# Performance work log

Hardware: AMD Instinct MI355X
Metric: run time of the kernel (lower is better)

## Reference

```python
"""Hybrid diffusion / flow-matching backbone: DEPTH post-norm (DeepNorm) layers over latent tokens, with an
un-noised context prefix that passes through the same layer weights.

Inputs:  x (BATCH, SEQ, D_MODEL) noisy latent tokens on a GRID_W-wide grid (row = t // GRID_W, col = t % GRID_W);
         c (BATCH, D_MODEL) conditioning vector; ctx (BATCH, CTX_LEN, D_MODEL) context tokens;
         c_ctx (D_MODEL,) learned constant modulation vector for context tokens; per-layer weights stacked on a
         leading DEPTH axis.
Output:  latent stream (BATCH, SEQ, D_MODEL).
Each layer: adaLN-modulated parallel token mixers (chunked spatial-gating MLP, short gated conv, differential
attention with 2-D axial rotary, per-group 2-D Fourier mixing) merged by per-channel sigmoid gates and one output
projection; then an expert-choice SwiGLU mixture of experts. Residual: x <- LN(alpha * x + gate * sublayer).
"""
import math
import jax, jax.numpy as jnp
from jax import lax

D_MODEL = 1024
BATCH = 8
SEQ = 2048
DEPTH = 4

GRID_W = 64
CTX_LEN = 256
N_BRANCH = 4
CHUNK = 128
A_GROUPS = 4
A_GDIM = 64
A_WIDTH = A_GROUPS * A_GDIM
B_WIDTH = 256
CONV_W = 3
C_HEADS = 4
C_HDIM = 64
C_VDIM = 2 * C_HDIM
C_WIDTH = C_HEADS * C_VDIM
D_GROUPS = 4
D_GDIM = 64
D_WIDTH = D_GROUPS * D_GDIM
A_COLS = 2 * A_WIDTH
B_COLS = 3 * B_WIDTH
QK_COLS = C_HEADS * 2 * C_HDIM
V_COLS = C_HEADS * C_VDIM
IN_COLS = A_COLS + B_COLS + 2 * QK_COLS + V_COLS + D_WIDTH
SPLIT_AT = (A_COLS, A_COLS + B_COLS, A_COLS + B_COLS + QK_COLS, A_COLS + B_COLS + 2 * QK_COLS, A_COLS + B_COLS + 2 * QK_COLS + V_COLS)
N_EXPERTS = 16
CAP_FACTOR = 2
EXPERT_HIDDEN = 1024
Q_BLOCK = 128
ROPE_BASE = 10000.0
DN_ALPHA = (2 * DEPTH) ** 0.25
DN_BETA = (8 * DEPTH) ** -0.25
LN_EPS = 1e-5
RMS_EPS = 1e-5


def layer_norm(x, g=None, b=None):
    xf = x.astype(jnp.float32)
    mu = jnp.mean(xf, axis=-1, keepdims=True)
    var = jnp.mean(jnp.square(xf - mu), axis=-1, keepdims=True)
    y = (xf - mu) * lax.rsqrt(var + LN_EPS)
    if g is not None:
        y = y * g.astype(jnp.float32) + b.astype(jnp.float32)
    return y.astype(x.dtype)


def adaln_params(cond, w, b):
    m = jax.nn.silu(cond) @ w + b
    return jnp.split(m[..., None, :], 6, axis=-1)


def modulate(x, shift, scale):
    return layer_norm(x) * (1 + scale) + shift


def axial_rope_tables(n):
    rows = n // GRID_W
    t = jnp.arange(rows * GRID_W)
    row = (t // GRID_W).astype(jnp.float32)
    col = (t % GRID_W).astype(jnp.float32)
    half = C_HDIM // 2
    inv = ROPE_BASE ** (-jnp.arange(0, half, 2, dtype=jnp.float32) / half)
    ang = jnp.concatenate([row[:, None] * inv, col[:, None] * inv], axis=-1)
    return jnp.cos(ang), jnp.sin(ang)


def apply_rope(t, cos, sin):
    bsz, n, h, i, d = t.shape
    tp = t.astype(jnp.float32).reshape(bsz, n, h, i, d // 2, 2)
    cs = cos[None, :, None, None, :]
    sn = sin[None, :, None, None, :]
    x1, x2 = tp[..., 0], tp[..., 1]
    out = jnp.stack([x1 * cs - x2 * sn, x1 * sn + x2 * cs], axis=-1)
    return out.reshape(t.shape).astype(t.dtype)


def split_proj(z):
    za, zb, q, k, v, zd = jnp.split(z, SPLIT_AT, axis=-1)
    bsz, n = z.shape[:2]
    q = q.reshape(bsz, n, C_HEADS, 2, C_HDIM)
    k = k.reshape(bsz, n, C_HEADS, 2, C_HDIM)
    v = v.reshape(bsz, n, C_HEADS, C_VDIM)
    return za, zb, q, k, v, zd


def chunk_sgu(za, ln_g, ln_b, w_sp, b_sp):
    z = jax.nn.gelu(za)
    u, v = jnp.split(z, 2, axis=-1)
    v = layer_norm(v, ln_g, ln_b)
    bsz, n, _ = v.shape
    v = v.reshape(bsz, n // CHUNK, CHUNK, A_GROUPS, A_GDIM)
    mix = jnp.einsum('gpq,bcqgd->bcpgd', w_sp, v) + b_sp.T[:, :, None]
    return u * mix.reshape(bsz, n, A_WIDTH)


def short_conv_gate(zb, conv_w):
    gb, gc, xv = jnp.split(zb, 3, axis=-1)
    y = gc * xv
    yp = jnp.pad(y, ((0, 0), (1, 1), (0, 0)))
    conv = yp[:, :-2] * conv_w[0] + yp[:, 1:-1] * conv_w[1] + yp[:, 2:] * conv_w[2]
    return gb * conv


def fourier_mix(zd):
    bsz, n, _ = zd.shape
    zg = zd.astype(jnp.float32).reshape(bsz, n, D_GROUPS, D_GDIM)
    f = jnp.fft.fft2(zg, axes=(1, 3), norm='ortho')
    return jnp.real(f).astype(zd.dtype).reshape(bsz, n, D_WIDTH)


def diff_attention(q, k, v, lam):
    s = jnp.einsum('bqhid,bkhid->bhiqk', q.astype(jnp.float32), k.astype(jnp.float32)) * (C_HDIM ** -0.5)
    p = jax.nn.softmax(s, axis=-1)
    a = p[:, :, 0] - lam * p[:, :, 1]
    return jnp.einsum('bhqk,bkhe->bqhe', a, v.astype(jnp.float32)).astype(v.dtype)


def blocked_diff_attention(q, k, v, lam):
    bsz, n = q.shape[:2]
    nb = n // Q_BLOCK
    qb = jnp.moveaxis(q.reshape(bsz, nb, Q_BLOCK, C_HEADS, 2, C_HDIM), 1, 0)
    out = lax.map(lambda qq: diff_attention(qq, k, v, lam), qb)
    return jnp.moveaxis(out, 0, 1).reshape(bsz, n, C_HEADS, C_VDIM)


def diff_post(o, subln_g, lam_init):
    bsz, n = o.shape[:2]
    of = o.astype(jnp.float32)
    of = of * lax.rsqrt(jnp.mean(of * of, axis=-1, keepdims=True) + RMS_EPS) * subln_g.astype(jnp.float32) * (1.0 - lam_init)
    return of.astype(o.dtype).reshape(bsz, n, C_WIDTH)


def merged_mixers(h, za, zb, yc, zd, sgu_ln_g, sgu_ln_b, w_sp, b_sp, conv_w, w_gate, b_gate, w_pa, w_pb, w_pc, w_pd, w_o):
    ya = chunk_sgu(za, sgu_ln_g, sgu_ln_b, w_sp, b_sp)
    yb = short_conv_gate(zb, conv_w)
    yd = fourier_mix(zd)
    g = jax.nn.sigmoid(h @ w_gate + b_gate)
    ga, gb, gc, gd = jnp.split(g, N_BRANCH, axis=-1)
    m = ga * (ya @ w_pa) + gb * (yb @ w_pb) + gc * (yc @ w_pc) + gd * (yd @ w_pd)
    return m @ w_o


def expert_choice_moe(h, w_router, w_g, w_u, w_d):
    bsz, n, _ = h.shape
    cap = (CAP_FACTOR * n) // N_EXPERTS
    aff = jax.nn.softmax((h @ w_router).astype(jnp.float32), axis=-1)
    gate, idx = lax.top_k(jnp.swapaxes(aff, 1, 2), cap)
    bidx = jnp.arange(bsz)[:, None, None]
    xe = h[bidx, idx]
    hid = jax.nn.silu(jnp.einsum('becd,edf->becf', xe, w_g)) * jnp.einsum('becd,edf->becf', xe, w_u)
    ye = jnp.einsum('becf,efd->becd', hid, w_d) * gate[..., None].astype(h.dtype)
    return jnp.zeros_like(h).at[bidx, idx].add(ye)


def setup_inputs(seed: int = 0) -> dict:
    key = jax.random.key(seed)
    ks = iter(jax.random.split(key, 40))
    L, D, E, F = DEPTH, D_MODEL, N_EXPERTS, EXPERT_HIDDEN

    def nrm(shape, scale):
        return jax.random.normal(next(ks), shape, jnp.float32) * scale

    return {
        'x': nrm((BATCH, SEQ, D), 1.0),
        'c': nrm((BATCH, D), 1.0),
        'ctx': nrm((BATCH, CTX_LEN, D), 1.0),
        'c_ctx': nrm((D,), 1.0),
        'w_ada': nrm((L, D, 6 * D), 0.5 * D ** -0.5),
        'b_ada': nrm((L, 6 * D), 0.01),
        'w_in': nrm((L, D, IN_COLS), D ** -0.5),
        'w_gate': nrm((L, D, N_BRANCH * D), D ** -0.5),
        'b_gate': nrm((L, N_BRANCH * D), 0.01),
        'sgu_ln_g': 1.0 + nrm((L, A_WIDTH), 0.01),
        'sgu_ln_b': nrm((L, A_WIDTH), 0.01),
        'w_sp': nrm((L, A_GROUPS, CHUNK, CHUNK), CHUNK ** -0.5),
        'b_sp': 1.0 + nrm((L, A_GROUPS, CHUNK), 0.01),
        'conv_w': nrm((L, CONV_W, B_WIDTH), CONV_W ** -0.5),
        'lam_q1': nrm((L, C_HDIM), 0.1),
        'lam_k1': nrm((L, C_HDIM), 0.1),
        'lam_q2': nrm((L, C_HDIM), 0.1),
        'lam_k2': nrm((L, C_HDIM), 0.1),
        'subln_g': 1.0 + nrm((L, C_VDIM), 0.01),
        'w_pa': nrm((L, A_WIDTH, D), A_WIDTH ** -0.5),
        'w_pb': nrm((L, B_WIDTH, D), B_WIDTH ** -0.5),
        'w_pc': nrm((L, C_WIDTH, D), C_WIDTH ** -0.5),
        'w_pd': nrm((L, D_WIDTH, D), D_WIDTH ** -0.5),
        'w_o': nrm((L, D, D), DN_BETA * D ** -0.5),
        'ln1_g': 1.0 + nrm((L, D), 0.01),
        'ln1_b': nrm((L, D), 0.01),
        'w_router': nrm((L, D, E), D ** -0.5),
        'w_exp_gate': nrm((L, E, D, F), D ** -0.5),
        'w_exp_up': nrm((L, E, D, F), D ** -0.5),
        'w_exp_down': nrm((L, E, F, D), DN_BETA * F ** -0.5),
        'ln2_g': 1.0 + nrm((L, D), 0.01),
        'ln2_b': nrm((L, D), 0.01),
    }


def reference(x, c, ctx, c_ctx, w_ada, b_ada, w_in, w_gate, b_gate, sgu_ln_g, sgu_ln_b, w_sp, b_sp, conv_w, lam_q1, lam_k1, lam_q2, lam_k2, subln_g, w_pa, w_pb, w_pc, w_pd, w_o, ln1_g, ln1_b, w_router, w_exp_gate, w_exp_up, w_exp_down, ln2_g, ln2_b):
    xl, xc = x, ctx
    n = x.shape[1]
    cos, sin = axial_rope_tables(n)
    for l in range(DEPTH):
        last = l == DEPTH - 1
        lam_init = 0.8 - 0.6 * math.exp(-0.3 * l)
        lam = (jnp.exp(jnp.sum(lam_q1[l].astype(jnp.float32) * lam_k1[l].astype(jnp.float32)))
               - jnp.exp(jnp.sum(lam_q2[l].astype(jnp.float32) * lam_k2[l].astype(jnp.float32))) + lam_init)
        ada_l = adaln_params(c, w_ada[l], b_ada[l])
        ada_c = adaln_params(c_ctx, w_ada[l], b_ada[l])
        mix_w = (sgu_ln_g[l], sgu_ln_b[l], w_sp[l], b_sp[l], conv_w[l], w_gate[l], b_gate[l],
                 w_pa[l], w_pb[l], w_pc[l], w_pd[l], w_o[l])
        moe_w = (w_router[l], w_exp_gate[l], w_exp_up[l], w_exp_down[l])

        hl = modulate(xl, ada_l[0], ada_l[1])
        hc = modulate(xc, ada_c[0], ada_c[1])
        za, zb, q, k, v, zd = split_proj(hl @ w_in[l])
        zca, zcb, qc, kc, vc, zcd = split_proj(hc @ w_in[l])
        q = apply_rope(q, cos, sin)
        k = apply_rope(k, cos, sin)
        k_all = jnp.concatenate([kc, k], axis=1)
        v_all = jnp.concatenate([vc, v], axis=1)
        yc_l = diff_post(blocked_diff_attention(q, k_all, v_all, lam), subln_g[l], lam_init)
        mix_l = merged_mixers(hl, za, zb, yc_l, zd, *mix_w)
        xl = layer_norm(DN_ALPHA * xl + ada_l[2] * mix_l, ln1_g[l], ln1_b[l])

        if not last:
            yc_c = diff_post(diff_attention(qc, kc, vc, lam), subln_g[l], lam_init)
            mix_c = merged_mixers(hc, zca, zcb, yc_c, zcd, *mix_w)
            xc = layer_norm(DN_ALPHA * xc + ada_c[2] * mix_c, ln1_g[l], ln1_b[l])
            hc2 = modulate(xc, ada_c[3], ada_c[4])
            xc = layer_norm(DN_ALPHA * xc + ada_c[5] * expert_choice_moe(hc2, *moe_w), ln2_g[l], ln2_b[l])

        hl2 = modulate(xl, ada_l[3], ada_l[4])
        xl = layer_norm(DN_ALPHA * xl + ada_l[5] * expert_choice_moe(hl2, *moe_w), ln2_g[l], ln2_b[l])
    return xl
```

## Files before the change

### kernel.hip

```cpp
#include <hip/hip_runtime.h>
#include <cstdio>
#include <cstdint>

#ifndef MK_N_LAUNCHES
#define MK_N_LAUNCHES 1
#endif
#ifndef GEMM_FAST
#define GEMM_FAST 0
#endif

#define GAS __attribute__((address_space(1)))
#define LAS __attribute__((address_space(3)))
typedef unsigned short bf16;
typedef short bf16x8 __attribute__((ext_vector_type(8)));
typedef short s16x4 __attribute__((ext_vector_type(4)));
typedef float f32x4 __attribute__((ext_vector_type(4)));
typedef float f32x2 __attribute__((ext_vector_type(2)));
typedef float f32x16 __attribute__((ext_vector_type(16)));
typedef unsigned u32x4 __attribute__((ext_vector_type(4)));
typedef unsigned u32x2 __attribute__((ext_vector_type(2)));

constexpr int D = 1024, NB = 8, SEQ = 2048, CTXL = 256, NL = 4;
constexpr int RL = NB * SEQ, RC = NB * CTXL, R = RL + RC;
constexpr int ZC = 3328, YC = 1280, PC = 4096, M2C = 2048;
constexpr int NE = 16, CAPL = 256, CAPC = 32;
constexpr int HROWS = NE * NB * CAPL + NE * NB * CAPC;
constexpr float LN_EPS = 1e-5f, RMS_EPS = 1e-5f, DN_ALPHA = 1.6817928305074290f;

constexpr size_t MiB = 1u << 20;
constexpr size_t WS_CTL = 0, CTL_ZERO_BYTES = 1 * MiB;
constexpr size_t WS_ADA = 1 * MiB;
constexpr size_t WS_LAM = 2 * MiB;
constexpr size_t WS_ROPE = 3 * MiB;
constexpr size_t WS_FCTX = 4 * MiB;
constexpr size_t WS_AFF = 5 * MiB;
constexpr size_t WS_IDX = 7 * MiB;
constexpr size_t WS_GV = 7 * MiB + 512 * 1024;
constexpr size_t WS_INV = 8 * MiB;
constexpr size_t WS_FLAT = 10 * MiB;
constexpr size_t WS_ZT = 26 * MiB;
constexpr size_t WS_X = 44 * MiB;
constexpr size_t WS_HL = 116 * MiB;
constexpr size_t WS_Y = 152 * MiB;
constexpr size_t WS_R1 = 197 * MiB;
constexpr size_t WS_R2 = 314 * MiB;
constexpr size_t WS_W = 458 * MiB;
constexpr size_t WL_IN = 0, WL_G = 7 * MiB, WL_P = 15 * MiB, WL_O = 19 * MiB, WL_GU = 23 * MiB, WL_D = 87 * MiB, WL_STRIDE = 119 * MiB;
constexpr size_t WS_END = WS_W + 4 * WL_STRIDE;
constexpr int CW_BAR = 4096;

__device__ __forceinline__ unsigned cvt_pk_bf16(float lo, float hi) { unsigned r; asm volatile("v_cvt_pk_bf16_f32 %0, %1, %2" : "=v"(r) : "v"(lo), "v"(hi)); return r; }
__device__ __forceinline__ float bf2f(unsigned short b) { return __uint_as_float((unsigned)b << 16); }
__device__ __forceinline__ float bflo(unsigned w) { return __uint_as_float(w << 16); }
__device__ __forceinline__ float bfhi(unsigned w) { return __uint_as_float(w & 0xffff0000u); }
__device__ __forceinline__ unsigned short f2bf(float f) { return (unsigned short)(cvt_pk_bf16(f, 0.f) & 0xffffu); }
__device__ __forceinline__ float wave_sum(float v) {
#pragma unroll
    for (int o = 1; o < 64; o <<= 1) v += __shfl_xor(v, o);
    return v;
}
__device__ __forceinline__ int wave_sum_i(int v) {
#pragma unroll
    for (int o = 1; o < 64; o <<= 1) v += __shfl_xor(v, o);
    return v;
}
__device__ __forceinline__ float sigmoid_f(float x) { return __builtin_amdgcn_rcpf(1.f + __expf(-x)); }
__device__ __forceinline__ float gelu_tanh(float x) { const float y = 0.7978845608028654f * (x + 0.044715f * x * x * x); return x * sigmoid_f(2.f * y); }
#define LDS_WAIT() asm volatile("s_waitcnt lgkmcnt(0)" ::: "memory")
#define VM_WAIT() asm volatile("s_waitcnt vmcnt(0)" ::: "memory")

__device__ __forceinline__ int tid_opaque(int wv) { unsigned z = 0u; asm volatile("" : "+v"(z)); return wv * 64 + (int)__builtin_amdgcn_mbcnt_hi(~0u, __builtin_amdgcn_mbcnt_lo(~0u, z)); }
#define XB_TMO      128
#define XB_XCNT(j)  (256  + 64 * (j))
#define XB_XSUB(j)  (1280 + 64 * (j))
#define XB_XGEN(j)  (2304 + 64 * (j))
#define XB_TOP      3328
#define XB_TOPGEN   3392
#define XCD_BAR_WORDS 3456
#define XB_SPIN_CAP (1u << 22)
__device__ __forceinline__ unsigned xb_ld(unsigned* p)              { return __hip_atomic_load(p, __ATOMIC_RELAXED, __HIP_MEMORY_SCOPE_AGENT); }
__device__ __forceinline__ unsigned xb_add(unsigned* p, unsigned v) { return __hip_atomic_fetch_add(p, v, __ATOMIC_RELAXED, __HIP_MEMORY_SCOPE_AGENT); }
__device__ __forceinline__ unsigned xb_xcc_id() { return (unsigned)__builtin_amdgcn_s_getreg((3 << 11) | 20) & 0xFu; }
#define XB_SPIN(cond, bar) do { unsigned _sp = 0; while (cond) { __builtin_amdgcn_s_sleep(1); \
    if ((++_sp & 255u) == 0u) { if (xb_ld(&(bar)[XB_TMO])) break; if (_sp > XB_SPIN_CAP) { atomicAdd(&(bar)[XB_TMO], 1u); break; } } } } while (0)
struct XcdBarrier { unsigned* bar; unsigned x; volatile LAS unsigned* st; };
__device__ __forceinline__ XcdBarrier xcd_barrier_post(unsigned* bar, volatile LAS unsigned* st) {
    XcdBarrier b; b.bar = bar; b.x = xb_xcc_id(); b.st = st;
    if (threadIdx.x == 0) (void)xb_add(&bar[XB_XCNT(b.x)], 1u);
    return b;
}
__device__ __forceinline__ void xcd_barrier_complete(unsigned* bar, unsigned x, unsigned& nloc, unsigned& nx) {
    const unsigned G = gridDim.x * gridDim.y * gridDim.z;
    unsigned sum, cnt, mine, sp = 0u;
    for (;;) {
        sum = 0u; cnt = 0u; mine = 0u;
#pragma unroll
        for (unsigned j = 0; j < 16; ++j) { const unsigned c = xb_ld(&bar[XB_XCNT(j)]); sum += c; cnt += (c > 0u) ? 1u : 0u; mine = (j == x) ? c : mine; }
        if (sum == G) break;
        __builtin_amdgcn_s_sleep(1);
        if ((++sp & 255u) == 0u) { if (xb_ld(&bar[XB_TMO])) break; if (sp > XB_SPIN_CAP) { atomicAdd(&bar[XB_TMO], 1u); break; } }
    }
    nloc = mine > 0u ? mine : 1u; nx = cnt > 0u ? cnt : 1u;
}
__device__ __forceinline__ void xcd_barrier(const XcdBarrier& b, int wv) {
    asm volatile("s_waitcnt vmcnt(0)" ::: "memory");
    __syncthreads();
    if (tid_opaque(wv) == 0) {
        unsigned* bar = b.bar;
        __builtin_amdgcn_s_waitcnt(0);
        unsigned nloc = b.st[0], nx = b.st[1];
        if (nloc == 0u) { xcd_barrier_complete(bar, b.x, nloc, nx); b.st[0] = nloc; b.st[1] = nx; }
        const unsigned old = xb_add(&bar[XB_XSUB(b.x)], 1u);
        const unsigned gen = old / nloc;
        if (old + 1u == (gen + 1u) * nloc) {
            __builtin_amdgcn_fence(__ATOMIC_RELEASE, "agent");
            asm volatile("s_waitcnt vmcnt(0)" ::: "memory");
            const unsigned og = xb_add(&bar[XB_TOP], 1u);
            const unsigned tg = og / nx;
            if (og + 1u == (tg + 1u) * nx) xb_add(&bar[XB_TOPGEN], 1u);
            else XB_SPIN(xb_ld(&bar[XB_TOPGEN]) == tg, bar);
            __builtin_amdgcn_fence(__ATOMIC_ACQUIRE, "agent");
            xb_add(&bar[XB_XGEN(b.x)], 1u);
            asm volatile("s_waitcnt vmcnt(0)" ::: "memory");
        } else {
            XB_SPIN(xb_ld(&bar[XB_XGEN(b.x)]) == gen, bar);
            __builtin_amdgcn_fence(__ATOMIC_ACQUIRE, "agent");
            asm volatile("s_waitcnt vmcnt(0)" ::: "memory");
        }
    }
    __syncthreads();
}

struct Args { const float* in[32]; float* out; unsigned char* ws; int ph_lo, ph_hi; };
enum { I_X = 0, I_C, I_CTX, I_CCTX, I_WADA, I_BADA, I_WIN, I_WGATE, I_BGATE, I_SGUG, I_SGUB, I_WSP, I_BSP, I_CONVW, I_LQ1, I_LK1, I_LQ2, I_LK2, I_SUBLN,
       I_WPA, I_WPB, I_WPC, I_WPD, I_WO, I_LN1G, I_LN1B, I_WROUTER, I_WEG, I_WEU, I_WED, I_LN2G, I_LN2B };

__device__ __forceinline__ const Args& fresh_args() { auto p = (const __attribute__((address_space(4))) Args*)__builtin_amdgcn_kernarg_segment_ptr(); asm volatile("" : "+s"(p)); return *(const Args*)p; }
struct Unit { const bf16* A; const bf16* B; const int* gidx; int lda, ldb, K, pm, pn, aux; };
__device__ __forceinline__ int perm32(int rho) { const int n = rho >> 4, i = rho & 15; return 8 * (i >> 2) + 4 * n + (i & 3); }

template <class Epi, class Sched>
__device__ __forceinline__ void gemm_phase_simple(LAS unsigned char* lds, const Sched& S, const Epi& E, int wv) {
    const int tid = tid_opaque(wv), wid = __builtin_amdgcn_readfirstlane(tid >> 6), lane = tid & 63, wr = wid >> 2, wc = wid & 3, fr = lane & 15, fq = lane >> 4;
    Unit u;
    for (int i = 0; S.next(i, u); ++i) {
        f32x4 acc[2][2][4][2];
#pragma unroll
        for (int a = 0; a < 2; ++a)
#pragma unroll
            for (int b = 0; b < 2; ++b)
#pragma unroll
                for (int m = 0; m < 4; ++m)
#pragma unroll
                    for (int n = 0; n < 2; ++n) acc[a][b][m][n] = (f32x4){0.f, 0.f, 0.f, 0.f};
        unsigned ao[2][4], bo[2][2];
#pragma unroll
        for (int ai = 0; ai < 2; ++ai)
#pragma unroll
            for (int m = 0; m < 4; ++m) { const int r = ai * 128 + wr * 64 + m * 16 + fr; const unsigned gr = u.gidx ? (unsigned)u.gidx[r] : (unsigned)r; ao[ai][m] = gr * (unsigned)u.lda + fq * 8; }
#pragma unroll
        for (int bj = 0; bj < 2; ++bj)
#pragma unroll
            for (int n = 0; n < 2; ++n) { const int slot = n * 16 + fr; const int rr = Epi::PERM ? perm32(slot) : slot; bo[bj][n] = (unsigned)(bj * 128 + wc * 32 + rr) * (unsigned)u.ldb + fq * 8; }
        for (int k0 = 0; k0 < u.K; k0 += 64) {
#pragma unroll
            for (int ai = 0; ai < 2; ++ai) {
                bf16x8 At[4][2];
#pragma unroll
                for (int m = 0; m < 4; ++m)
#pragma unroll
                    for (int k = 0; k < 2; ++k) At[m][k] = *(const bf16x8*)(u.A + k0 + k * 32 + ao[ai][m]);
#pragma unroll
                for (int bj = 0; bj < 2; ++bj) {
                    bf16x8 Bf[2][2];
#pragma unroll
                    for (int n = 0; n < 2; ++n)
#pragma unroll
                        for (int k = 0; k < 2; ++k) Bf[n][k] = *(const bf16x8*)(u.B + k0 + k * 32 + bo[bj][n]);
#pragma unroll
                    for (int m = 0; m < 4; ++m)
#pragma unroll
                        for (int n = 0; n < 2; ++n)
#pragma unroll
                            for (int k = 0; k < 2; ++k) acc[ai][bj][m][n] = __builtin_amdgcn_mfma_f32_16x16x32_bf16(Bf[n][k], At[m][k], acc[ai][bj][m][n], 0, 0, 0);
                }
            }
        }
        E(acc, u, wr, wc, fr, fq);
    }
}


constexpr int HTB = 128 * 64 * 2, GATHER_OFF = 131072 + 1024;
__device__ __forceinline__ int lds_byte(int r, int c) { const int st = (r >> 4) * 2 + (c >> 5), rr = r & 15, cc = c & 31, ob = rr * 64 + cc * 2; return st * 1024 + (ob ^ (((ob >> 9) & 1) << 5)); }
__device__ __forceinline__ void stage_rc(int b, int& Rr, int& Cc) { const int st = b / 1024, sb = b % 1024, swz = sb ^ (((sb >> 9) & 1) << 5); Rr = (st >> 1) * 16 + swz / 64; Cc = (st & 1) * 32 + (swz % 64) / 2; }
template <class Epi, class Sched>
__device__ __forceinline__ void gemm_phase(LAS unsigned char* lds, const Sched& S, const Epi& E, int wv) {
    const int tid = tid_opaque(wv), wid = __builtin_amdgcn_readfirstlane(tid >> 6), lane = tid & 63, wr = wid >> 2, wc = wid & 3, fr = lane & 15, fq = lane >> 4;
    Unit cur, nxt; int ui = 0;
    if (!S.next(0, cur)) return;
    if (Sched::GATHER) {
        LAS int* gl = (LAS int*)(lds + GATHER_OFF);
        Unit t_;
        for (int i = 0; S.next(i, t_); ++i) if (tid < 256) gl[i * 256 + tid] = t_.gidx[tid];
        __syncthreads();
    }
    int sR[2], sC[2], sRb[2];
#pragma unroll
    for (int i = 0; i < 2; ++i) { int Rr, Cc; stage_rc(tid * 16 + i * 8192, Rr, Cc); sR[i] = Rr; sC[i] = Cc; sRb[i] = Epi::PERM ? ((Rr & ~31) + perm32(Rr & 31)) : Rr; }
    const unsigned ldsw = (unsigned)wid * 1024u;
    const int aoff = lds_byte(wr * 64 + fr, fq * 8), boff = lds_byte(wc * 32 + fr, fq * 8);
    unsigned vA[2][2], vB[2]; size_t hB;
#define G_OFFS(u_, ui_) do { _Pragma("unroll") for (int h_ = 0; h_ < 2; ++h_) _Pragma("unroll") for (int i_ = 0; i_ < 2; ++i_) { const int r_ = h_ * 128 + sR[i_]; \
        const unsigned gr_ = Sched::GATHER ? (unsigned)((LAS int*)(lds + GATHER_OFF))[(ui_) * 256 + r_] : (unsigned)r_; vA[h_][i_] = (gr_ * (unsigned)(u_).lda + (unsigned)sC[i_]) * 2u; } \
        _Pragma("unroll") for (int i_ = 0; i_ < 2; ++i_) vB[i_] = ((unsigned)sRb[i_] * (unsigned)(u_).ldb + (unsigned)sC[i_]) * 2u; hB = (size_t)(u_).ldb * 256; } while (0)
#define G_SA(b, h) (((b) * 2 + (h)) * HTB)
#define G_SB(b, h) ((4 + (b) * 2 + (h)) * HTB)
#define G_STAGE(bufoff, gbase, voff) do { _Pragma("unroll") for (int _i = 0; _i < 2; ++_i) \
        __builtin_amdgcn_global_load_lds((const unsigned*)((const char*)(gbase) + (voff)[_i]), (LAS unsigned*)(lds + (bufoff) + ldsw + _i * 8192), 16, 0, 0); } while (0)
#define G_LDA(dst, b, h) do { _Pragma("unroll") for (int m = 0; m < 4; ++m) _Pragma("unroll") for (int k = 0; k < 2; ++k) dst[m][k] = *(const LAS bf16x8*)(lds + G_SA(b, h) + aoff + m * 2048 + k * 1024); } while (0)
#define G_LDB(dst, b, h) do { _Pragma("unroll") for (int n = 0; n < 2; ++n) _Pragma("unroll") for (int k = 0; k < 2; ++k) dst[n][k] = *(const LAS bf16x8*)(lds + G_SB(b, h) + boff + n * 2048 + k * 1024); } while (0)
#define G_MMA(ai, bj, At_, Bt_) do { __builtin_amdgcn_s_setprio(1); _Pragma("unroll") for (int m = 0; m < 4; ++m) _Pragma("unroll") for (int n = 0; n < 2; ++n) _Pragma("unroll") for (int k = 0; k < 2; ++k) \
        acc[ai][bj][m][n] = __builtin_amdgcn_mfma_f32_16x16x32_bf16(Bt_[n][k], At_[m][k], acc[ai][bj][m][n], 0, 0, 0); __builtin_amdgcn_s_setprio(0); } while (0)
#define G_WAIT_V(n) asm volatile("s_waitcnt vmcnt(" #n ")" ::: "memory")
#define G_WAIT_L(n) asm volatile("s_waitcnt lgkmcnt(" #n ")" ::: "memory")
#define G_BAR __builtin_amdgcn_s_barrier()
#define G_SCHED __builtin_amdgcn_sched_barrier(0)
    f32x4 acc[2][2][4][2];
#pragma unroll
    for (int a = 0; a < 2; ++a)
#pragma unroll
        for (int b = 0; b < 2; ++b)
#pragma unroll
            for (int m = 0; m < 4; ++m)
#pragma unroll
                for (int n = 0; n < 2; ++n) acc[a][b][m][n] = (f32x4){0.f, 0.f, 0.f, 0.f};
    bf16x8 At[4][2], B0[2][2], B1[2][2];
    const char* cA = (const char*)cur.A; const char* cB = (const char*)cur.B;
    const size_t kstep = 128;
    G_OFFS(cur, 0);
    G_STAGE(G_SB(0, 0), cB, vB); G_STAGE(G_SB(0, 1), cB + hB, vB); G_STAGE(G_SA(0, 0), cA, vA[0]); G_STAGE(G_SA(0, 1), cA, vA[1]);
    if (wr == 1) G_BAR;
    G_WAIT_V(2); G_BAR;
    G_STAGE(G_SB(1, 0), cB + kstep, vB); G_STAGE(G_SA(1, 0), cA + kstep, vA[0]); G_STAGE(G_SB(1, 1), cB + hB + kstep, vB);
    G_WAIT_V(6); G_BAR;
    for (;;) {
        const bool has_next = S.next(ui + 1, nxt);
        const char* nA = has_next ? (const char*)nxt.A : cA; const char* nB = has_next ? (const char*)nxt.B : cB;
        const int nt = cur.K >> 6;
        for (int t = 0; t < nt; t += 2) {
            const bool last = (t == nt - 2);
            const char* a1 = cA + (size_t)(t + 1) * kstep;
            const char* a2 = last ? nA : cA + (size_t)(t + 2) * kstep; const char* b2 = last ? nB : cB + (size_t)(t + 2) * kstep;
            const char* a3 = a2 + kstep; const char* b3 = b2 + kstep;
            G_LDB(B0, 0, 0); G_LDB(B1, 0, 1); G_SCHED; G_LDA(At, 0, 0); G_STAGE(G_SA(1, 1), a1, vA[1]);
            if (last && has_next) G_OFFS(nxt, ui + 1);
            G_WAIT_V(8); G_WAIT_L(0); G_BAR; G_MMA(0, 0, At, B0); G_MMA(0, 1, At, B1); G_BAR; G_SCHED;
            G_LDA(At, 0, 1); G_STAGE(G_SB(0, 0), b2, vB); G_STAGE(G_SB(0, 1), b2 + hB, vB); G_STAGE(G_SA(0, 0), a2, vA[0]);
            G_WAIT_V(8); G_WAIT_L(0); G_BAR; G_MMA(1, 0, At, B0); G_MMA(1, 1, At, B1); G_BAR; G_SCHED;
            G_LDB(B0, 1, 0); G_LDB(B1, 1, 1); G_SCHED; G_LDA(At, 1, 0); G_STAGE(G_SA(0, 1), a2, vA[1]);
            G_WAIT_V(8); G_WAIT_L(0); G_BAR; G_MMA(0, 0, At, B0); G_MMA(0, 1, At, B1); G_BAR; G_SCHED;
            G_LDA(At, 1, 1); G_STAGE(G_SB(1, 0), b3, vB); G_STAGE(G_SB(1, 1), b3 + hB, vB); G_STAGE(G_SA(1, 0), a3, vA[0]);
            G_WAIT_V(8); G_WAIT_L(0); G_BAR; G_MMA(1, 0, At, B0); G_MMA(1, 1, At, B1); G_BAR; G_SCHED;
        }
        if (wr == 0) G_BAR;
        E(acc, cur, wr, wc, fr, fq);
        if (!has_next) break;
#pragma unroll
        for (int a = 0; a < 2; ++a)
#pragma unroll
            for (int b = 0; b < 2; ++b)
#pragma unroll
                for (int m = 0; m < 4; ++m)
#pragma unroll
                    for (int n = 0; n < 2; ++n) acc[a][b][m][n] = (f32x4){0.f, 0.f, 0.f, 0.f};
        cur = nxt; cA = nA; cB = nB; ++ui;
        if (wr == 1) G_BAR;
    }
    G_WAIT_V(0);
    G_BAR;
#undef G_OFFS
#undef G_SA
#undef G_SB
#undef G_STAGE
#undef G_LDA
#undef G_LDB
#undef G_MMA
#undef G_WAIT_V
#undef G_WAIT_L
#undef G_BAR
#undef G_SCHED
}

#define EPI_ROWS_BEGIN _Pragma("unroll") for (int ai = 0; ai < 2; ++ai) _Pragma("unroll") for (int m = 0; m < 4; ++m) { const int rl = ai * 128 + wr * 64 + m * 16 + fr;
#define EPI_ROWS_END }
__device__ __forceinline__ u32x4 pack8(const f32x4 a, const f32x4 b) { u32x4 w; w.x = cvt_pk_bf16(a[0], a[1]); w.y = cvt_pk_bf16(a[2], a[3]); w.z = cvt_pk_bf16(b[0], b[1]); w.w = cvt_pk_bf16(b[2], b[3]); return w; }
__device__ __forceinline__ void unpack8(const u32x4 w, float (&f)[8]) { f[0] = bflo(w.x); f[1] = bfhi(w.x); f[2] = bflo(w.y); f[3] = bfhi(w.y); f[4] = bflo(w.z); f[5] = bfhi(w.z); f[6] = bflo(w.w); f[7] = bfhi(w.w); }

struct EpiIn {
    static constexpr bool PERM = true;
    bf16* Z; bf16* ZT; const float* ropec; const float* ropes;
    __device__ __forceinline__ void operator()(const f32x4 (&acc)[2][2][4][2], const Unit& u, int wr, int wc, int fr, int fq) const {
        const int pn = u.pn; const bool lat = u.pm < 64;
        EPI_ROWS_BEGIN
            const int row = u.pm * 256 + rl;
#pragma unroll
            for (int bj = 0; bj < 2; ++bj) {
                const int col0 = pn * 256 + bj * 128 + wc * 32 + 8 * fq;
                f32x4 v0 = acc[ai][bj][m][0], v1 = acc[ai][bj][m][1];
                if (pn < 2) {
#pragma unroll
                    for (int j = 0; j < 4; ++j) { v0[j] = gelu_tanh(v0[j]); v1[j] = gelu_tanh(v1[j]); }
                } else if (pn >= 5 && pn <= 8 && lat) {
                    const int t = row & 2047, p0 = (col0 & 63) >> 1;
                    const f32x4 cs = *(const f32x4*)(ropec + t * 32 + p0), sn = *(const f32x4*)(ropes + t * 32 + p0);
                    const f32x4 a = v0, b = v1;
                    v0[0] = a[0] * cs[0] - a[1] * sn[0]; v0[1] = a[0] * sn[0] + a[1] * cs[0];
                    v0[2] = a[2] * cs[1] - a[3] * sn[1]; v0[3] = a[2] * sn[1] + a[3] * cs[1];
                    v1[0] = b[0] * cs[2] - b[1] * sn[2]; v1[1] = b[0] * sn[2] + b[1] * cs[2];
                    v1[2] = b[2] * cs[3] - b[3] * sn[3]; v1[3] = b[2] * sn[3] + b[3] * cs[3];
                }
                if (pn < 11) {
                    *(u32x4*)(Z + (size_t)row * ZC + col0) = pack8(v0, v1);
                } else {
                    const int cc = col0 - pn * 256;
#pragma unroll
                    for (int j = 0; j < 8; ++j) {
                        const float val = j < 4 ? v0[j & 3] : v1[j & 3];
                        size_t o;
                        if (lat) { const int b = row >> 11, n = row & 2047; o = ((size_t)(b * 256 + cc + j)) * 4096 + (pn == 12 ? 2048 : 0) + n; }
                        else { const int rc = row - RL, b = rc >> 8, n = rc & 255; o = (size_t)8 * 256 * 4096 + ((size_t)(b * 256 + cc + j)) * 512 + (pn == 12 ? 256 : 0) + n; }
                        ZT[o] = f2bf(val);
                    }
                }
            }
        EPI_ROWS_END
    }
};
struct EpiStoreBf16 {
    static constexpr bool PERM = true;
    bf16* O; int ldc;
    __device__ __forceinline__ void operator()(const f32x4 (&acc)[2][2][4][2], const Unit& u, int wr, int wc, int fr, int fq) const {
        EPI_ROWS_BEGIN
#pragma unroll
            for (int bj = 0; bj < 2; ++bj) { const int col0 = u.pn * 256 + bj * 128 + wc * 32 + 8 * fq;
                *(u32x4*)(O + (size_t)(u.aux + rl) * ldc + col0) = pack8(acc[ai][bj][m][0], acc[ai][bj][m][1]); }
        EPI_ROWS_END
    }
};
struct EpiGate {
    static constexpr bool PERM = true;
    const bf16* P; bf16* M2; const float* bgate;
    __device__ __forceinline__ void operator()(const f32x4 (&acc)[2][2][4][2], const Unit& u, int wr, int wc, int fr, int fq) const {
        const int p = u.pn >> 3, cb = (u.pn & 7) * 128 + wc * 32 + 8 * fq;
        float b0[8], b1[8];
        { const f32x4 x0 = *(const f32x4*)(bgate + (2 * p) * 1024 + cb), x1 = *(const f32x4*)(bgate + (2 * p) * 1024 + cb + 4), y0 = *(const f32x4*)(bgate + (2 * p + 1) * 1024 + cb), y1 = *(const f32x4*)(bgate + (2 * p + 1) * 1024 + cb + 4);
#pragma unroll
          for (int j = 0; j < 4; ++j) { b0[j] = x0[j]; b0[4 + j] = x1[j]; b1[j] = y0[j]; b1[4 + j] = y1[j]; } }
        EPI_ROWS_BEGIN
            const size_t row = (size_t)u.pm * 256 + rl;
            float p0[8], p1[8];
            unpack8(*(const u32x4*)(P + row * PC + (2 * p) * 1024 + cb), p0);
            unpack8(*(const u32x4*)(P + row * PC + (2 * p + 1) * 1024 + cb), p1);
            f32x4 o0, o1;
#pragma unroll
            for (int j = 0; j < 4; ++j) {
                o0[j] = sigmoid_f(acc[ai][0][m][0][j] + b0[j]) * p0[j] + sigmoid_f(acc[ai][1][m][0][j] + b1[j]) * p1[j];
                o1[j] = sigmoid_f(acc[ai][0][m][1][j] + b0[4 + j]) * p0[4 + j] + sigmoid_f(acc[ai][1][m][1][j] + b1[4 + j]) * p1[4 + j];
            }
            *(u32x4*)(M2 + row * M2C + p * 1024 + cb) = pack8(o0, o1);
        EPI_ROWS_END
    }
};
struct EpiF32 {
    static constexpr bool PERM = false;
    float* C; int ldc;
    __device__ __forceinline__ void operator()(const f32x4 (&acc)[2][2][4][2], const Unit& u, int wr, int wc, int fr, int fq) const {
        EPI_ROWS_BEGIN
            float* rowp = C + ((size_t)u.pm * 256 + rl) * ldc + u.pn * 256 + wc * 32 + 4 * fq;
#pragma unroll
            for (int bj = 0; bj < 2; ++bj)
#pragma unroll
                for (int n = 0; n < 2; ++n) *(f32x4*)(rowp + bj * 128 + n * 16) = acc[ai][bj][m][n];
        EPI_ROWS_END
    }
};
struct EpiSwiglu {
    static constexpr bool PERM = true;
    bf16* HID;
    __device__ __forceinline__ void operator()(const f32x4 (&acc)[2][2][4][2], const Unit& u, int wr, int wc, int fr, int fq) const {
        EPI_ROWS_BEGIN
            f32x4 o0, o1;
#pragma unroll
            for (int j = 0; j < 4; ++j) { const float g0 = acc[ai][0][m][0][j], g1 = acc[ai][0][m][1][j];
                o0[j] = g0 * sigmoid_f(g0) * acc[ai][1][m][0][j]; o1[j] = g1 * sigmoid_f(g1) * acc[ai][1][m][1][j]; }
            *(u32x4*)(HID + ((size_t)u.pm * 256 + rl) * 1024 + u.pn * 128 + wc * 32 + 8 * fq) = pack8(o0, o1);
        EPI_ROWS_END
    }
};
struct EpiDown {
    static constexpr bool PERM = true;
    bf16* YE; const float* GV;
    __device__ __forceinline__ void operator()(const f32x4 (&acc)[2][2][4][2], const Unit& u, int wr, int wc, int fr, int fq) const {
        EPI_ROWS_BEGIN
            const size_t row = (size_t)u.pm * 256 + rl; const float g = GV[row];
#pragma unroll
            for (int bj = 0; bj < 2; ++bj) *(u32x4*)(YE + row * 1024 + u.pn * 256 + bj * 128 + wc * 32 + 8 * fq) = pack8(acc[ai][bj][m][0] * g, acc[ai][bj][m][1] * g);
        EPI_ROWS_END
    }
};

struct SchedIn {
    static constexpr bool GATHER = false;
    const bf16* HL; const bf16* W; int G, c; bool last;
    __device__ __forceinline__ bool next(int i, Unit& u) const {
        const int idx = i * G + c; int pm, pn;
        if (!last) { if (idx >= 72 * 13) return false; pm = idx / 13; pn = idx % 13; }
        else { if (idx >= 64 * 13 + 32) return false; if (idx < 64 * 13) { pm = idx / 13; pn = idx % 13; } else { const int q = idx - 64 * 13; pm = 64 + (q >> 2); pn = 7 + (q & 3); } }
        u.A = HL + (size_t)pm * 256 * D; u.B = W + (size_t)pn * 256 * D; u.gidx = nullptr; u.lda = D; u.ldb = D; u.K = D; u.pm = pm; u.pn = pn; u.aux = 0; return true;
    }
};
struct SchedFourier {
    static constexpr bool GATHER = false;
    const bf16* FL; const bf16* FC; const bf16* ZT; int G, c; bool last;
    __device__ __forceinline__ bool next(int i, Unit& u) const {
        const int idx = i * G + c; if (idx >= (last ? 64 : 72)) return false;
        u.gidx = nullptr; u.pn = 4;
        if (idx < 64) { const int b = idx >> 3, pm = idx & 7; u.A = FL + (size_t)pm * 256 * 4096; u.B = ZT + (size_t)b * 256 * 4096; u.lda = 4096; u.ldb = 4096; u.K = 4096; u.pm = idx; u.aux = b * 2048 + pm * 256; }
        else { const int b = idx - 64; u.A = FC; u.B = ZT + (size_t)8 * 256 * 4096 + (size_t)b * 256 * 512; u.lda = 512; u.ldb = 512; u.K = 512; u.pm = idx; u.aux = RL + b * 256; }
        return true;
    }
};
struct SchedP {
    static constexpr bool GATHER = false;
    const bf16* Y; const bf16* W; int G, c, npan;
    __device__ __forceinline__ bool next(int i, Unit& u) const {
        const int idx = i * G + c; if (idx >= npan * 16) return false;
        const int pm = idx >> 4, q = idx & 15, br = q >> 2, pnl = q & 3;
        const int coff = br == 0 ? 0 : (br == 1 ? 256 : (br == 2 ? 512 : 1024));
        u.A = Y + (size_t)pm * 256 * YC + coff; u.B = W + ((size_t)br * 1024 + pnl * 256) * 512; u.gidx = nullptr; u.lda = YC; u.ldb = 512; u.K = br == 2 ? 512 : 256; u.pm = pm; u.pn = q; u.aux = pm * 256; return true;
    }
};
struct SchedGate {
    static constexpr bool GATHER = false;
    const bf16* HL; const bf16* W; int G, c, npan;
    __device__ __forceinline__ bool next(int i, Unit& u) const {
        const int idx = i * G + c; if (idx >= npan * 16) return false;
        const int pm = idx >> 4, tn = idx & 15;
        u.A = HL + (size_t)pm * 256 * D; u.B = W + (size_t)tn * 256 * D; u.gidx = nullptr; u.lda = D; u.ldb = D; u.K = D; u.pm = pm; u.pn = tn; u.aux = 0; return true;
    }
};
struct SchedWo {
    static constexpr bool GATHER = false;
    const bf16* M2; const bf16* W; int G, c, npan;
    __device__ __forceinline__ bool next(int i, Unit& u) const {
        const int idx = i * G + c; if (idx >= npan * 4) return false;
        const int pm = idx >> 2, pn = idx & 3;
        u.A = M2 + (size_t)pm * 256 * M2C; u.B = W + (size_t)pn * 256 * M2C; u.gidx = nullptr; u.lda = M2C; u.ldb = M2C; u.K = M2C; u.pm = pm; u.pn = pn; u.aux = 0; return true;
    }
};
struct SchedE1 {
    static constexpr bool GATHER = true;
    const bf16* HL; const bf16* W; const int* IDX; int G, c, npanel;
    __device__ __forceinline__ bool next(int i, Unit& u) const {
        const int idx = i * G + c; if (idx >= npanel * 8) return false;
        const int panel = idx >> 3, tn = idx & 7, e = panel < 128 ? (panel >> 3) : (panel - 128);
        u.A = HL; u.B = W + ((size_t)e * 2048 + tn * 256) * D; u.gidx = IDX + panel * 256; u.lda = D; u.ldb = D; u.K = D; u.pm = panel; u.pn = tn; u.aux = e; return true;
    }
};
struct SchedE2 {
    static constexpr bool GATHER = false;
    const bf16* HID; const bf16* W; int G, c, npanel;
    __device__ __forceinline__ bool next(int i, Unit& u) const {
        const int idx = i * G + c; if (idx >= npanel * 4) return false;
        const int panel = idx >> 2, pn = idx & 3, e = panel < 128 ? (panel >> 3) : (panel - 128);
        u.A = HID + (size_t)panel * 256 * 1024; u.B = W + ((size_t)e * 1024 + pn * 256) * 1024; u.gidx = nullptr; u.lda = 1024; u.ldb = 1024; u.K = 1024; u.pm = panel; u.pn = pn; u.aux = e; return true;
    }
};

constexpr int AT_SHM_V = 64 * 128 * 2, AT_SHM_K = 64 * 64 * 2;
#define KSWZ64(row, colB) ((row) * 128 + ((colB) ^ ((((row) >> 1) & 7) << 4)))
#define SBAR() __builtin_amdgcn_sched_barrier(0)
__device__ __forceinline__ int crow(int r, int hi) { return (r & 3) + 8 * (r >> 2) + 4 * hi; }
constexpr float AT_SCALE = 0.125f, AT_THR = 8.f;
__device__ __forceinline__ void partialSM(f32x16& p0, f32x16& p1, float& m_reg, float& mn, float& alpha) {
    constexpr float C = AT_SCALE * 1.4426950408889634f;
    float pmax = p0[0];
#pragma unroll
    for (int r = 1; r < 16; ++r) pmax = fmaxf(pmax, p0[r]);
#pragma unroll
    for (int r = 0; r < 16; ++r) pmax = fmaxf(pmax, p1[r]);
    { auto rr = __builtin_amdgcn_permlane32_swap(__float_as_uint(pmax), __float_as_uint(pmax), false, false);
      pmax = fmaxf(__uint_as_float(rr[0]), __uint_as_float(rr[1])); }
    if (__builtin_expect(__all(pmax - m_reg <= AT_THR / AT_SCALE), 1)) { mn = m_reg; alpha = 1.f; }
    else { mn = fmaxf(m_reg, pmax); alpha = __builtin_amdgcn_exp2f((m_reg - mn) * C); m_reg = mn; }
    const float mnC = -mn * C;
#pragma unroll
    for (int r = 0; r < 16; ++r) p0[r] = fmaf(p0[r], C, mnC);
#pragma unroll
    for (int r = 0; r < 16; ++r) p1[r] = fmaf(p1[r], C, mnC);
#pragma unroll
    for (int r = 0; r < 16; ++r) p0[r] = __builtin_amdgcn_exp2f(p0[r]);
}
__device__ __forceinline__ void finishSM(f32x16& p0, f32x16& p1, float alpha, float& l_reg, bf16x8& pa0, bf16x8& pa1, bf16x8& pa2, bf16x8& pa3) {
#pragma unroll
    for (int r = 0; r < 16; ++r) p1[r] = __builtin_amdgcn_exp2f(p1[r]);
    float ps = 0;
#pragma unroll
    for (int r = 0; r < 16; ++r) ps += p0[r];
#pragma unroll
    for (int r = 0; r < 16; ++r) ps += p1[r];
    { auto rr = __builtin_amdgcn_permlane32_swap(__float_as_uint(ps), __float_as_uint(ps), false, false);
      ps = __uint_as_float(rr[0]) + __uint_as_float(rr[1]); }
    l_reg = l_reg * alpha + ps;
#define PK4(P, BASE, OUT) do { unsigned a0 = cvt_pk_bf16(P[BASE + 0], P[BASE + 1]), a1 = cvt_pk_bf16(P[BASE + 2], P[BASE + 3]);   \
    unsigned b0 = cvt_pk_bf16(P[BASE + 4], P[BASE + 5]), b1 = cvt_pk_bf16(P[BASE + 6], P[BASE + 7]);                              \
    auto r0 = __builtin_amdgcn_permlane32_swap(a0, b0, false, false); auto r1 = __builtin_amdgcn_permlane32_swap(a1, b1, false, false); \
    u32x4 w = {r0[0], r1[0], r0[1], r1[1]}; OUT = *reinterpret_cast<bf16x8*>(&w); } while (0)
    PK4(p0, 0, pa0); PK4(p0, 8, pa1); PK4(p1, 0, pa2); PK4(p1, 8, pa3);
#undef PK4
}
__device__ __forceinline__ void qkt(f32x16& p0, f32x16& p1, const LAS char* Ks, const bf16x8 (&qr)[4], int r32, int hi) {
    p0 = f32x16{}; p1 = f32x16{};
#pragma unroll
    for (int d0 = 0; d0 < 4; ++d0) { const int cb = (d0 * 16 + hi * 8) * 2;
        const bf16x8 b0 = *(const LAS bf16x8*)(Ks + KSWZ64(r32, cb));
        const bf16x8 b1 = *(const LAS bf16x8*)(Ks + KSWZ64(32 + r32, cb));
        p0 = __builtin_amdgcn_mfma_f32_32x32x16_bf16(b0, qr[d0], p0, 0, 0, 0);
        p1 = __builtin_amdgcn_mfma_f32_32x32x16_bf16(b1, qr[d0], p1, 0, 0, 0); }
}
__device__ __forceinline__ int v_st(int k, int c) { const int kk = (k & ~0xC) | ((k & 4) << 1) | ((k & 8) >> 1); return ((kk >> 3) * 4 + (c >> 5)) * 512 + ((kk & 7) * 32 + (c & 31)) * 2; }
__device__ __forceinline__ int v_rd_base(int lane) { return ((lane & 3) << 3) | (((lane >> 2) & 3) << 6) | (((lane >> 4) & 1) << 5) | (((lane >> 5) & 1) << 8); }
constexpr int v_rd_off(int d0, int ks, int half) { return d0 * 512 + ks * 4096 + half * 2048; }
template <int OFF> __device__ __forceinline__ s16x4 tr_read(int vb) {
    s16x4 r; asm volatile("ds_read_b64_tr_b16 %0, %1 offset:%2" : "=&v"(r) : "v"(vb), "i"(OFF) : "memory"); return r;
}
template <int D0> __device__ __forceinline__ void pv_one(f32x16& od, int vb, bf16x8 pa0, bf16x8 pa1, bf16x8 pa2, bf16x8 pa3) {
    const s16x4 l0 = tr_read<v_rd_off(D0, 0, 0)>(vb), h0 = tr_read<v_rd_off(D0, 0, 1)>(vb), l1 = tr_read<v_rd_off(D0, 1, 0)>(vb), h1 = tr_read<v_rd_off(D0, 1, 1)>(vb);
    const s16x4 l2 = tr_read<v_rd_off(D0, 2, 0)>(vb), h2 = tr_read<v_rd_off(D0, 2, 1)>(vb), l3 = tr_read<v_rd_off(D0, 3, 0)>(vb), h3 = tr_read<v_rd_off(D0, 3, 1)>(vb);
    asm volatile("s_waitcnt lgkmcnt(0)" ::: "memory"); SBAR();
#define PK(L, H) (bf16x8){L[0], L[1], L[2], L[3], H[0], H[1], H[2], H[3]}
    od = __builtin_amdgcn_mfma_f32_32x32x16_bf16(pa0, PK(l0, h0), od, 0, 0, 0);
    od = __builtin_amdgcn_mfma_f32_32x32x16_bf16(pa1, PK(l1, h1), od, 0, 0, 0);
    od = __builtin_amdgcn_mfma_f32_32x32x16_bf16(pa2, PK(l2, h2), od, 0, 0, 0);
    od = __builtin_amdgcn_mfma_f32_32x32x16_bf16(pa3, PK(l3, h3), od, 0, 0, 0);
#undef PK
}
__device__ __forceinline__ void pv_d0(f32x16 (&o)[4], int vb, bf16x8 pa0, bf16x8 pa1, bf16x8 pa2, bf16x8 pa3) {
    pv_one<0>(o[0], vb, pa0, pa1, pa2, pa3); pv_one<1>(o[1], vb, pa0, pa1, pa2, pa3); pv_one<2>(o[2], vb, pa0, pa1, pa2, pa3); pv_one<3>(o[3], vb, pa0, pa1, pa2, pa3);
}
template <int pass> __device__ __forceinline__ void attn_pass(const bf16* Z, float* O1, int qrow0, int crow0, int lrow0, int ntc, int nt, int h, LAS char* lds, int wv) {
    const int tid = tid_opaque(wv), wid = tid >> 6, lane = tid & 63, r32 = lane & 31, hi = lane >> 5;
    LAS char* V_lds = lds; LAS char* K_lds = lds + 2 * AT_SHM_V;
    LAS float* ws = (LAS float*)(lds + 2 * AT_SHM_V + 2 * AT_SHM_K) + wid * 64; LAS float* li_l = ws; LAS float* al_l = ws + 32;
    const int sr = tid >> 4, sc = (tid & 15) * 8, vst0 = v_st(sr, sc), vst1 = v_st(32 + sr, sc);
    const int srk = tid >> 3, sck = (tid & 7) * 8;
    const int vgo0 = sr * ZC + sc, kgo0 = srk * ZC + sck, kst0 = KSWZ64(srk, sck * 2);
    const int vb0 = (int)(uintptr_t)V_lds + v_rd_base(lane);
    {
        float m_reg = -1e30f, l_reg = 0; f32x16 o[4] = {}; bf16x8 qr[4];
        const bf16* Qw = Z + (size_t)(qrow0 + wid * 32 + r32) * ZC + 1280 + h * 128 + pass * 64 + hi * 8;
#pragma unroll
        for (int d0 = 0; d0 < 4; ++d0) qr[d0] = *(const bf16x8*)(Qw + d0 * 16);
        const bf16* Kc = Z + 1792 + h * 128 + pass * 64; const bf16* Vc = Z + 2304 + h * 128;
        struct { bf16x8 vs0, vs1, ks0; } sr_[2];
#define KROW(t) ((t) < ntc ? crow0 + (t) * 64 : lrow0 + ((t) - ntc) * 64)
#define SLOAD(i, t) do { const size_t _r = (size_t)__builtin_amdgcn_readfirstlane(KROW(t)) * ZC; const bf16* _v = Vc + _r; const bf16* _k = Kc + _r; \
    sr_[i].vs0 = *(const bf16x8*)(_v + vgo0); sr_[i].vs1 = *(const bf16x8*)(_v + vgo0 + 32 * ZC); sr_[i].ks0 = *(const bf16x8*)(_k + kgo0); } while (0)
#define SWRITE(b, i) do { *(LAS bf16x8*)(V_lds + (b) * AT_SHM_V + vst0) = sr_[i].vs0; *(LAS bf16x8*)(V_lds + (b) * AT_SHM_V + vst1) = sr_[i].vs1; \
    *(LAS bf16x8*)(K_lds + (b) * AT_SHM_K + kst0) = sr_[i].ks0; } while (0)
#define SWAIT() asm volatile("s_waitcnt vmcnt(3)" ::: "memory")
#define RESC(a) do { if (__any((a) < 1.f)) { if (hi == 0) al_l[r32] = (a); asm volatile("s_waitcnt lgkmcnt(0)" ::: "memory"); \
    _Pragma("unroll") for (int d = 0; d < 4; ++d) _Pragma("unroll") for (int r = 0; r < 16; ++r) o[d][r] *= al_l[crow(r, hi)]; } } while (0)
        f32x16 pA0, pA1, pB0, pB1; float mnA, mnB, alA, alB; bf16x8 pa0, pa1, pa2, pa3;
        __syncthreads();
        SLOAD(0, 0); asm volatile("s_waitcnt vmcnt(0)" ::: "memory"); SWRITE(0, 0); __syncthreads();
        qkt(pA0, pA1, K_lds, qr, r32, hi); partialSM(pA0, pA1, m_reg, mnA, alA);
        SLOAD(1, 1); if (2 < nt) SLOAD(0, 2);
        SWAIT(); SWRITE(1, 1); __syncthreads();
        for (int j = 1; j + 1 < nt; j += 2) {
            SBAR(); qkt(pB0, pB1, K_lds + AT_SHM_K, qr, r32, hi);
            finishSM(pA0, pA1, alA, l_reg, pa0, pa1, pa2, pa3); SBAR();
            SLOAD(1, j + 2); SBAR();
            pv_d0(o, vb0, pa0, pa1, pa2, pa3); partialSM(pB0, pB1, m_reg, mnB, alB);
            __syncthreads(); SWAIT(); SWRITE(0, 0);
            RESC(alB); __syncthreads();
            SBAR(); qkt(pA0, pA1, K_lds, qr, r32, hi);
            finishSM(pB0, pB1, alB, l_reg, pa0, pa1, pa2, pa3); SBAR();
            if (j + 3 < nt) SLOAD(0, j + 3); SBAR();
            pv_d0(o, vb0 + AT_SHM_V, pa0, pa1, pa2, pa3); partialSM(pA0, pA1, m_reg, mnA, alA);
            __syncthreads(); SWAIT(); SWRITE(1, 1);
            RESC(alA); __syncthreads();
        }
        SBAR(); qkt(pB0, pB1, K_lds + AT_SHM_K, qr, r32, hi);
        finishSM(pA0, pA1, alA, l_reg, pa0, pa1, pa2, pa3); SBAR();
        pv_d0(o, vb0, pa0, pa1, pa2, pa3); partialSM(pB0, pB1, m_reg, mnB, alB);
        __syncthreads(); RESC(alB);
        finishSM(pB0, pB1, alB, l_reg, pa0, pa1, pa2, pa3); SBAR();
        pv_d0(o, vb0 + AT_SHM_V, pa0, pa1, pa2, pa3);
        if (hi == 0) li_l[r32] = l_reg; asm volatile("s_waitcnt lgkmcnt(0)" ::: "memory");
#pragma unroll
        for (int r = 0; r < 16; ++r) { const float rl_ = __builtin_amdgcn_rcpf(li_l[crow(r, hi)]);
#pragma unroll
            for (int d0 = 0; d0 < 4; ++d0) o[d0][r] *= rl_; }
        const int orow0 = qrow0 + wid * 32;
        float* Op = O1 + (size_t)pass * ((size_t)R * 512);
#pragma unroll
        for (int r = 0; r < 16; ++r)
#pragma unroll
            for (int d0 = 0; d0 < 4; ++d0) Op[(size_t)(orow0 + crow(r, hi)) * 512 + h * 128 + d0 * 32 + r32] = o[d0][r];
    }
#undef KROW
#undef SLOAD
#undef SWRITE
#undef SWAIT
#undef RESC
}
__device__ __forceinline__ void attn_combine(float* O1, bf16* Y, int qrow0, int h, float lam, float osc, const float* subg, int wv) {
    const int tid = tid_opaque(wv), wid = tid >> 6, lane = tid & 63;
    asm volatile("s_waitcnt vmcnt(0)" ::: "memory");
    {
        const float* O2 = O1 + (size_t)R * 512; const int orow0 = qrow0 + wid * 32;
        const float g0 = subg[lane] * osc, g1 = subg[64 + lane] * osc;
        for (int rr = 0; rr < 32; ++rr) {
            const size_t o_ = (size_t)(orow0 + rr) * 512 + h * 128 + lane;
            const float a0 = __hip_atomic_load(O1 + o_, __ATOMIC_RELAXED, __HIP_MEMORY_SCOPE_AGENT), a1 = __hip_atomic_load(O1 + o_ + 64, __ATOMIC_RELAXED, __HIP_MEMORY_SCOPE_AGENT);
            const float b0 = __hip_atomic_load(O2 + o_, __ATOMIC_RELAXED, __HIP_MEMORY_SCOPE_AGENT), b1 = __hip_atomic_load(O2 + o_ + 64, __ATOMIC_RELAXED, __HIP_MEMORY_SCOPE_AGENT);
            const float v0 = a0 - lam * b0, v1 = a1 - lam * b1;
            const float ss = wave_sum(v0 * v0 + v1 * v1);
            const float rs = 1.0f / sqrtf(ss * (1.f / 128.f) + RMS_EPS);
            bf16* yr = Y + (size_t)(orow0 + rr) * YC + 512 + h * 128 + lane;
            yr[0] = f2bf(v0 * rs * g0); yr[64] = f2bf(v1 * rs * g1);
        }
    }
}

__device__ __forceinline__ void row_stats(const f32x4 (&v)[4], float& mean, float& rstd) {
    float s = 0.f;
#pragma unroll
    for (int j = 0; j < 4; ++j) s += (v[j][0] + v[j][1]) + (v[j][2] + v[j][3]);
    mean = wave_sum(s) * (1.f / D); float q = 0.f;
#pragma unroll
    for (int j = 0; j < 4; ++j) { const f32x4 d = v[j] - mean; q += (d[0] * d[0] + d[1] * d[1]) + (d[2] * d[2] + d[3] * d[3]); }
    rstd = 1.0f / sqrtf(wave_sum(q) * (1.f / D) + LN_EPS);
}
__device__ __forceinline__ void store_h(bf16* HLrow, const f32x4 (&v)[4], float mean, float rstd, const float* shift, const float* scale, int lane) {
#pragma unroll
    for (int j = 0; j < 4; ++j) { const int c = 4 * lane + 256 * j; const f32x4 sh = *(const f32x4*)(shift + c), sc = *(const f32x4*)(scale + c);
        const f32x4 h = (v[j] - mean) * rstd * (sc + 1.f) + sh; u32x2 w; w.x = cvt_pk_bf16(h[0], h[1]); w.y = cvt_pk_bf16(h[2], h[3]); *(u32x2*)(HLrow + c) = w; }
}
template <int MODE>
__device__ __forceinline__ void ph_ln(const Args& a, int l, bool last, LAS unsigned char* lds, int G, int wg, int wv) {
    const int tid = tid_opaque(wv), lane = tid & 63, wave = tid >> 6, gw = wg * 8 + wave, NGW = G * 8;
    float* X = (float*)(a.ws + WS_X); bf16* HL = (bf16*)(a.ws + WS_HL); const float* ADA = (const float*)(a.ws + WS_ADA);
    LAS float* wr_l = (LAS float*)lds;
    if (MODE == 1) {
        const float* wrt = a.in[I_WROUTER] + (size_t)l * D * NE;
        for (int i = tid; i < D * NE; i += 512) { const int k = i >> 4, e = i & 15; wr_l[e * D + k] = wrt[i]; }
        __syncthreads();
    }
    const int nrows = (MODE != 0 && last) ? RL : R;
    for (int row = gw; row < nrows; row += NGW) {
        const int bc = row < RL ? (row >> 11) : 8;
        f32x4 v[4]; float mean, rstd;
        if (MODE == 0) {
            const float* src = row < RL ? a.in[I_X] + (size_t)row * D : a.in[I_CTX] + (size_t)(row - RL) * D;
#pragma unroll
            for (int j = 0; j < 4; ++j) { v[j] = *(const f32x4*)(src + 4 * lane + 256 * j); *(f32x4*)(X + (size_t)row * D + 4 * lane + 256 * j) = v[j]; }
            row_stats(v, mean, rstd);
            const float* ad = ADA + (size_t)(0 * 9 + bc) * 6144;
            store_h(HL + (size_t)row * D, v, mean, rstd, ad, ad + 1024, lane);
        } else {
            const float* ad = ADA + (size_t)(l * 9 + bc) * 6144;
            const float* gate = ad + (MODE == 1 ? 2048 : 5120);
            if (MODE == 1) {
                const float* T = (const float*)(a.ws + WS_R2) + (size_t)row * D;
#pragma unroll
                for (int j = 0; j < 4; ++j) { const int c = 4 * lane + 256 * j; v[j] = *(const f32x4*)(X + (size_t)row * D + c) * DN_ALPHA + *(const f32x4*)(gate + c) * *(const f32x4*)(T + c); }
            } else {
                const int* INV = (const int*)(a.ws + WS_INV) + (size_t)row * 16; const bf16* YE = (const bf16*)(a.ws + WS_R2 + 72 * MiB);
                const int myinv = lane < 16 ? INV[lane] : -1;
                f32x4 mo[4];
#pragma unroll
                for (int j = 0; j < 4; ++j) mo[j] = (f32x4){0.f, 0.f, 0.f, 0.f};
                for (int e = 0; e < 16; ++e) { const int r = __shfl(myinv, e);
                    if (r >= 0) {
#pragma unroll
                        for (int j = 0; j < 4; ++j) { const u32x2 w = *(const u32x2*)(YE + (size_t)r * 1024 + 4 * lane + 256 * j); mo[j][0] += bflo(w.x); mo[j][1] += bfhi(w.x); mo[j][2] += bflo(w.y); mo[j][3] += bfhi(w.y); }
                    } }
#pragma unroll
                for (int j = 0; j < 4; ++j) { const int c = 4 * lane + 256 * j; v[j] = *(const f32x4*)(X + (size_t)row * D + c) * DN_ALPHA + *(const f32x4*)(gate + c) * mo[j]; }
            }
            row_stats(v, mean, rstd);
            const float* g = a.in[MODE == 1 ? I_LN1G : I_LN2G] + l * D; const float* b = a.in[MODE == 1 ? I_LN1B : I_LN2B] + l * D;
#pragma unroll
            for (int j = 0; j < 4; ++j) { const int c = 4 * lane + 256 * j; v[j] = (v[j] - mean) * rstd * *(const f32x4*)(g + c) + *(const f32x4*)(b + c); *(f32x4*)(X + (size_t)row * D + c) = v[j];
                if (MODE == 2 && last) *(f32x4*)(a.out + (size_t)row * D + c) = v[j]; }
            if (MODE == 1 || !last) {
                row_stats(v, mean, rstd);
                const float* ad2 = MODE == 1 ? ad + 3072 : ADA + (size_t)((l + 1) * 9 + bc) * 6144;
                store_h(HL + (size_t)row * D, v, mean, rstd, ad2, ad2 + 1024, lane);
                if (MODE == 1) {
                    float lg[16];
#pragma unroll
                    for (int e = 0; e < 16; ++e) lg[e] = 0.f;
#pragma unroll
                    for (int j = 0; j < 4; ++j) { const int c = 4 * lane + 256 * j; const f32x4 sh = *(const f32x4*)(ad2 + c), sc = *(const f32x4*)(ad2 + 1024 + c);
                        const f32x4 h = (v[j] - mean) * rstd * (sc + 1.f) + sh;
#pragma unroll
                        for (int e = 0; e < 16; ++e) { const f32x4 w = *(const LAS f32x4*)(wr_l + e * D + c); lg[e] += (h[0] * w[0] + h[1] * w[1]) + (h[2] * w[2] + h[3] * w[3]); } }
                    float mx = -1e30f;
#pragma unroll
                    for (int e = 0; e < 16; ++e) { lg[e] = wave_sum(lg[e]); mx = fmaxf(mx, lg[e]); }
                    float se = 0.f;
#pragma unroll
                    for (int e = 0; e < 16; ++e) { lg[e] = expf(lg[e] - mx); se += lg[e]; }
                    float mine = 0.f;
#pragma unroll
                    for (int e = 0; e < 16; ++e) mine = (lane == e) ? lg[e] : mine;
                    float* AFF = (float*)(a.ws + WS_AFF);
                    if (lane < 16) {
                        if (row < RL) AFF[((size_t)(row >> 11) * 16 + lane) * 2048 + (row & 2047)] = mine / se;
                        else { const int rc = row - RL; AFF[(size_t)8 * 16 * 2048 + ((size_t)(rc >> 8) * 16 + lane) * 256 + (rc & 255)] = mine / se; }
                    }
                }
            }
        }
    }
}

__device__ __forceinline__ int block_excl_scan(int v, LAS int* wtot, int lane, int wave, int& total) {
    int inc = v;
#pragma unroll
    for (int o = 1; o < 64; o <<= 1) { const int t = __shfl_up(inc, o); if (lane >= o) inc += t; }
    if (lane == 63) wtot[wave] = inc;
    __syncthreads();
    int base = 0, tot = 0;
#pragma unroll
    for (int w = 0; w < 8; ++w) { const int x = wtot[w]; tot += x; if (w < wave) base += x; }
    __syncthreads();
    total = tot; return base + inc - v;
}
__device__ __forceinline__ void ph_topk(const Args& a, bool last, LAS unsigned char* lds, int G, int wg, int wv) {
    const int tid = tid_opaque(wv), lane = tid & 63, wave = tid >> 6;
    LAS unsigned* cnt = (LAS unsigned*)lds; LAS int* wtot = (LAS int*)(lds + 256);
    const float* AFF = (const float*)(a.ws + WS_AFF); int* IDX = (int*)(a.ws + WS_IDX); float* GV = (float*)(a.ws + WS_GV); int* INV = (int*)(a.ws + WS_INV);
    const int nunits = last ? 128 : 256;
    for (int u = wg; u < nunits; u += G) {
        const bool lat = u < 128; const int b = lat ? (u >> 4) : ((u - 128) >> 4), e = u & 15;
        const int n = lat ? 2048 : 256, cap = lat ? CAPL : CAPC;
        const float* af = lat ? AFF + ((size_t)b * 16 + e) * 2048 : AFF + (size_t)8 * 16 * 2048 + ((size_t)b * 16 + e) * 256;
        const int rowbase = lat ? b * 2048 : RL + b * 256;
        const int hid0 = lat ? (e * 8 + b) * 256 : 32768 + e * 256 + b * 32;
        unsigned key[4]; const int t0 = 4 * tid;
        if (t0 < n) { const u32x4 kv = *(const u32x4*)(af + t0); key[0] = kv.x; key[1] = kv.y; key[2] = kv.z; key[3] = kv.w; } else { key[0] = key[1] = key[2] = key[3] = 0u; }
        if (tid < 32) cnt[tid] = 0u;
        __syncthreads();
        unsigned prefix = 0u; int rem = cap;
        for (int bit = 30; bit >= 0; --bit) {
            const unsigned want = (prefix >> bit) | 1u;
            int c = 0;
#pragma unroll
            for (int j = 0; j < 4; ++j) c += ((key[j] >> bit) == want) ? 1 : 0;
            c = wave_sum_i(c);
            if (lane == 0 && c) __hip_atomic_fetch_add(&cnt[bit], (unsigned)c, __ATOMIC_RELAXED, __HIP_MEMORY_SCOPE_WORKGROUP);
            __syncthreads();
            const int tot = (int)cnt[bit];
            if (tot >= rem) prefix |= (1u << bit); else rem -= tot;
        }
        int eqc = 0;
#pragma unroll
        for (int j = 0; j < 4; ++j) eqc += (key[j] == prefix) ? 1 : 0;
        int dummy; int eqb = block_excl_scan(eqc, wtot, lane, wave, dummy);
        bool sel[4]; int selc = 0;
#pragma unroll
        for (int j = 0; j < 4; ++j) { bool s = key[j] > prefix; if (key[j] == prefix) { s = eqb < rem; ++eqb; } sel[j] = s; selc += s ? 1 : 0; }
        int slot = block_excl_scan(selc, wtot, lane, wave, dummy);
        if (t0 < n) {
#pragma unroll
            for (int j = 0; j < 4; ++j) { const int row = rowbase + t0 + j;
                if (sel[j]) { IDX[hid0 + slot] = row; GV[hid0 + slot] = __uint_as_float(key[j]); INV[(size_t)row * 16 + e] = hid0 + slot; ++slot; }
                else INV[(size_t)row * 16 + e] = -1; }
        }
        __syncthreads();
    }
}

__device__ __forceinline__ void ph_prep(const Args& a, int l, bool last, LAS unsigned char* lds, int G, int wg, int wv) {
    const int tid = tid_opaque(wv), lane = tid & 63, wave = __builtin_amdgcn_readfirstlane(tid >> 6);
    const bf16* Z = (const bf16*)(a.ws + WS_R1); bf16* Y = (bf16*)(a.ws + WS_Y);
    LAS float* vln = (LAS float*)lds;
    const int nch = last ? 128 : 144;
    for (int ck = wg; ck < nch; ck += G) {
        const int r0 = ck * 128;
        {
            const f32x4 g = *(const f32x4*)(a.in[I_SGUG] + l * 256 + 4 * lane), bb = *(const f32x4*)(a.in[I_SGUB] + l * 256 + 4 * lane);
            for (int i = 0; i < 16; ++i) { const int r = wave * 16 + i; const u32x2 w = *(const u32x2*)(Z + (size_t)(r0 + r) * ZC + 256 + 4 * lane);
                f32x4 x = {bflo(w.x), bfhi(w.x), bflo(w.y), bfhi(w.y)};
                const float mean = wave_sum((x[0] + x[1]) + (x[2] + x[3])) * (1.f / 256.f); x = x - mean;
                const float var = wave_sum((x[0] * x[0] + x[1] * x[1]) + (x[2] * x[2] + x[3] * x[3])) * (1.f / 256.f);
                const float rstd = 1.0f / sqrtf(var + LN_EPS);
                *(LAS f32x4*)(vln + r * 256 + 4 * lane) = x * rstd * g + bb; }
        }
        __syncthreads();
        {
            const int g = wave & 3, ph = wave >> 2, c = g * 64 + lane;
            const float* W = a.in[I_WSP] + ((size_t)(l * 4 + g) * 128) * 128; const float* bsp = a.in[I_BSP] + (l * 4 + g) * 128;
            for (int pb = 0; pb < 16; ++pb) {
                const int p0 = ph * 64 + pb * 4; float acc[4] = {0.f, 0.f, 0.f, 0.f};
                for (int q = 0; q < 128; q += 4) {
                    f32x4 w4[4];
#pragma unroll
                    for (int i = 0; i < 4; ++i) w4[i] = *(const f32x4*)(W + (size_t)(p0 + i) * 128 + q);
#pragma unroll
                    for (int qq = 0; qq < 4; ++qq) { const float vq = vln[(q + qq) * 256 + c];
#pragma unroll
                        for (int i = 0; i < 4; ++i) acc[i] += w4[i][qq] * vq; }
                }
#pragma unroll
                for (int i = 0; i < 4; ++i) { const int p = p0 + i; const float uu = bf2f(Z[(size_t)(r0 + p) * ZC + c]);
                    Y[(size_t)(r0 + p) * YC + c] = f2bf(uu * (acc[i] + bsp[p])); }
            }
        }
        {
            const int c = tid & 255, h0 = (tid >> 8) * 64; const int seqlen = r0 < RL ? 2048 : 256;
            const float w0 = a.in[I_CONVW][(l * 3 + 0) * 256 + c], w1 = a.in[I_CONVW][(l * 3 + 1) * 256 + c], w2 = a.in[I_CONVW][(l * 3 + 2) * 256 + c];
            auto yv = [&](int row) -> float { return bf2f(Z[(size_t)row * ZC + 768 + c]) * bf2f(Z[(size_t)row * ZC + 1024 + c]); };
            const int rs = r0 + h0;
            float prev = (rs % seqlen) != 0 ? yv(rs - 1) : 0.f, cur = yv(rs);
            for (int i = 0; i < 64; ++i) { const int row = rs + i; const float nxt = ((row + 1) % seqlen) != 0 ? yv(row + 1) : 0.f;
                const float gb = bf2f(Z[(size_t)row * ZC + 512 + c]);
                Y[(size_t)row * YC + 256 + c] = f2bf(gb * (w0 * prev + w1 * cur + w2 * nxt)); prev = cur; cur = nxt; }
        }
        __syncthreads();
    }
}

__device__ __forceinline__ void ph_ada(const Args& a, LAS unsigned char* lds, int G, int wg, int wv) {
    const int tid = tid_opaque(wv);
    LAS float* sc = (LAS float*)lds; LAS float* red = sc + 9 * 1024;
    for (int i = tid; i < 9 * 1024; i += 512) { const int bc = i >> 10, k = i & 1023; const float v = bc < 8 ? a.in[I_C][bc * 1024 + k] : a.in[I_CCTX][k]; sc[i] = v / (1.f + expf(-v)); }
    __syncthreads();
    float* ADA = (float*)(a.ws + WS_ADA);
    for (int u = wg; u < 96; u += G) {
        const int l = u / 24, cb = u % 24, cl = tid & 255, col = cb * 256 + cl, kh = tid >> 8;
        const float* w = a.in[I_WADA] + (size_t)l * 1024 * 6144 + col;
        float acc[9];
#pragma unroll
        for (int bc = 0; bc < 9; ++bc) acc[bc] = 0.f;
#pragma unroll 8
        for (int k = kh * 512; k < kh * 512 + 512; ++k) { const float wv = w[(size_t)k * 6144];
#pragma unroll
            for (int bc = 0; bc < 9; ++bc) acc[bc] += sc[bc * 1024 + k] * wv; }
        if (kh == 1) {
#pragma unroll
            for (int bc = 0; bc < 9; ++bc) red[cl * 9 + bc] = acc[bc]; }
        __syncthreads();
        if (kh == 0) { const float bv = a.in[I_BADA][l * 6144 + col];
#pragma unroll
            for (int bc = 0; bc < 9; ++bc) ADA[(size_t)(l * 9 + bc) * 6144 + col] = acc[bc] + red[cl * 9 + bc] + bv; }
        __syncthreads();
    }
}
template <class RowMap>
__device__ __forceinline__ void transpose_item(const float* W, int ldw, int k0, int n0, const RowMap& rm, LAS float* scr, int lane) {
#pragma unroll 8
    for (int i = 0; i < 32; ++i) { const int kk = 2 * i + (lane >> 5); scr[kk * 33 + (lane & 31)] = W[(size_t)(k0 + kk) * ldw + n0 + (lane & 31)]; }
    LDS_WAIT(); asm volatile("" ::: "memory");
    const int c = lane & 7;
#pragma unroll
    for (int j = 0; j < 4; ++j) { const int n = (lane >> 3) + 8 * j; const LAS float* s = scr + (8 * c) * 33 + n;
        u32x4 o; o.x = cvt_pk_bf16(s[0 * 33], s[1 * 33]); o.y = cvt_pk_bf16(s[2 * 33], s[3 * 33]); o.z = cvt_pk_bf16(s[4 * 33], s[5 * 33]); o.w = cvt_pk_bf16(s[6 * 33], s[7 * 33]);
        *(u32x4*)(rm(n0 + n) + k0 + 8 * c) = o; }
    LDS_WAIT(); asm volatile("" ::: "memory");
}
__device__ __forceinline__ void ph_weights(const Args& a, LAS unsigned char* lds, int G, int wg, int wv) {
    const int tid = tid_opaque(wv), lane = tid & 63, wave = __builtin_amdgcn_readfirstlane(tid >> 6), gw = wg * 8 + wave, NGW = G * 8;
    LAS float* scr = (LAS float*)(lds + wave * 16384);
    constexpr int C0 = 1408, C1 = C0 + 2048, C2 = C1 + 128, C3 = C2 + 128, C4 = C3 + 256, C5 = C4 + 128, C6 = C5 + 512, C7 = C6 + 512, C8 = C7 + 8192, C9 = C8 + 8192, C10 = C9 + 8192;
    for (int it = gw; it < NL * C10; it += NGW) {
        const int l = it / C10, r = it % C10;
        unsigned char* wl = a.ws + WS_W + (size_t)l * WL_STRIDE;
        if (r < C0) { const int kb = r / 88, nb = r % 88; bf16* dst = (bf16*)(wl + WL_IN);
            transpose_item(a.in[I_WIN] + (size_t)l * D * 3072, 3072, kb * 64, nb * 32, [=](int n) { return dst + (size_t)n * D; }, scr, lane); }
        else if (r < C1) { const int q = r - C0, kb = q / 128, nb = q % 128; bf16* dst = (bf16*)(wl + WL_G);
            transpose_item(a.in[I_WGATE] + (size_t)l * D * 4096, 4096, kb * 64, nb * 32,
                           [=](int n) { const int br = n >> 10, cc = n & 1023; return dst + (size_t)(((br >> 1) * 8 + (cc >> 7)) * 256 + (br & 1) * 128 + (cc & 127)) * D; }, scr, lane); }
        else if (r < C5) { int q, br, K; if (r < C2) { q = r - C1; br = 0; K = 256; } else if (r < C3) { q = r - C2; br = 1; K = 256; } else if (r < C4) { q = r - C3; br = 2; K = 512; } else { q = r - C4; br = 3; K = 256; }
            const float* src = a.in[I_WPA + br] + (size_t)l * K * D; const int kb = q / 32, nb = q % 32; bf16* dst = (bf16*)(wl + WL_P) + (size_t)br * 1024 * 512;
            transpose_item(src, D, kb * 64, nb * 32, [=](int n) { return dst + (size_t)n * 512; }, scr, lane); }
        else if (r < C7) { const int q = (r - C5) & 511, half = (r - C5) >> 9, kb = q / 32, nb = q % 32; bf16* dst = (bf16*)(wl + WL_O) + half * 1024;
            transpose_item(a.in[I_WO] + (size_t)l * D * D, D, kb * 64, nb * 32, [=](int n) { return dst + (size_t)n * M2C; }, scr, lane); }
        else if (r < C9) { const int up = r >= C8 ? 1 : 0, q = r - (up ? C8 : C7), e = q >> 9, qq = q & 511, kb = qq / 32, nb = qq % 32; bf16* dst = (bf16*)(wl + WL_GU) + (size_t)e * 2048 * D;
            transpose_item(a.in[up ? I_WEU : I_WEG] + ((size_t)l * NE + e) * D * D, D, kb * 64, nb * 32, [=](int n) { return dst + (size_t)((n >> 7) * 256 + up * 128 + (n & 127)) * D; }, scr, lane); }
        else { const int q = r - C9, e = q >> 9, qq = q & 511, kb = qq / 32, nb = qq % 32; bf16* dst = (bf16*)(wl + WL_D) + (size_t)e * D * D;
            transpose_item(a.in[I_WED] + ((size_t)l * NE + e) * D * D, D, kb * 64, nb * 32, [=](int n) { return dst + (size_t)n * D; }, scr, lane); }
    }
    __syncthreads();
    LAS float* ct = (LAS float*)lds;
    LAS float* wt = ct + 2048;
    for (int i = tid; i < 2048; i += 512) ct[i] = cospif((float)i * (1.f / 1024.f));
    __syncthreads();
    {
        bf16* FL = (bf16*)(a.ws + WS_FLAT); bf16* FC = (bf16*)(a.ws + WS_FCTX);
        const float sL = 0.022097086912079608f  , sC = 0.0625f  ;
        for (size_t i = (size_t)wg * 512 + tid; i < (size_t)2048 * 4096; i += (size_t)G * 512) { const int k1 = (int)(i >> 12), kk = (int)(i & 4095);
            const int n = kk & 2047, m = (k1 * n) & 2047; const float v = kk < 2048 ? ct[m] : -ct[(m + 1536) & 2047];
            FL[i] = f2bf(v * sL); }
        for (int i = wg * 512 + tid; i < 256 * 512; i += G * 512) { const int k1 = i >> 9, kk = i & 511; const int n = kk & 255, m = ((k1 * n) & 255) * 8;
            const float v = kk < 256 ? ct[m] : -ct[(m + 1536) & 2047]; FC[i] = f2bf(v * sC); }
    }
    {
        float* rc = (float*)(a.ws + WS_ROPE); float* rs = rc + 2048 * 32;
        for (int i = wg * 512 + tid; i < 2048 * 32; i += G * 512) { const int t = i >> 5, p = i & 31; const int j = p & 15;
            const float inv = powf(10000.0f, -(float)(2 * j) / 32.0f); const float pos = p < 16 ? (float)(t >> 6) : (float)(t & 63); const float ang = pos * inv;
            rc[i] = cosf(ang); rs[i] = sinf(ang); }
        if (wg == 0 && tid < NL) { const int l = tid; float s1 = 0.f, s2 = 0.f;
            for (int k = 0; k < 64; ++k) { s1 += a.in[I_LQ1][l * 64 + k] * a.in[I_LK1][l * 64 + k]; s2 += a.in[I_LQ2][l * 64 + k] * a.in[I_LK2][l * 64 + k]; }
            ((float*)(a.ws + WS_LAM))[l] = expf(s1) - expf(s2) + (0.8f - 0.6f * expf(-0.3f * (float)l)); }
    }
    for (int u = wg; u < NL * 64; u += G) {
        const int l = u >> 6, k0 = (u & 63) * 16;
        __syncthreads();
        for (int i = tid; i < 16 * 256; i += 512) wt[i] = a.in[I_WIN][((size_t)l * D + k0 + (i >> 8)) * 3072 + 2816 + (i & 255)];
        __syncthreads();
        const int o = tid, ty = o >> 8, g = (o >> 6) & 3, k2 = o & 63;
        float acc[16];
#pragma unroll
        for (int kr = 0; kr < 16; ++kr) acc[kr] = 0.f;
        for (int c = 0; c < 64; ++c) { const int m = ((k2 * c) & 63) * 32; const float tw = ty == 0 ? ct[m] : ct[(m + 1536) & 2047];
#pragma unroll
            for (int kr = 0; kr < 16; ++kr) acc[kr] += wt[kr * 256 + g * 64 + c] * tw; }
        bf16* dst = (bf16*)(a.ws + WS_W + (size_t)l * WL_STRIDE + WL_IN) + (size_t)(2816 + o) * D + k0;
        u32x4 w0, w1;
        w0.x = cvt_pk_bf16(acc[0] * 0.125f, acc[1] * 0.125f); w0.y = cvt_pk_bf16(acc[2] * 0.125f, acc[3] * 0.125f); w0.z = cvt_pk_bf16(acc[4] * 0.125f, acc[5] * 0.125f); w0.w = cvt_pk_bf16(acc[6] * 0.125f, acc[7] * 0.125f);
        w1.x = cvt_pk_bf16(acc[8] * 0.125f, acc[9] * 0.125f); w1.y = cvt_pk_bf16(acc[10] * 0.125f, acc[11] * 0.125f); w1.z = cvt_pk_bf16(acc[12] * 0.125f, acc[13] * 0.125f); w1.w = cvt_pk_bf16(acc[14] * 0.125f, acc[15] * 0.125f);
        *(u32x4*)dst = w0; *(u32x4*)(dst + 8) = w1;
    }
    __syncthreads();
}

constexpr int LDS_BYTES = 147456, MISC_OFF = 131072 + 320;
constexpr int NPH = 3 + NL * 10;
__global__ void __launch_bounds__(512, 2) fwd_kernel(Args a_unused) {
    extern __shared__ __attribute__((aligned(16))) unsigned char lds_raw[];
    LAS unsigned char* lds = (LAS unsigned char*)lds_raw;
    const int tid = threadIdx.x, G = gridDim.x, wg = blockIdx.x, wv = __builtin_amdgcn_readfirstlane(threadIdx.x >> 6);
    volatile LAS unsigned* MISC = (volatile LAS unsigned*)(lds + MISC_OFF);
    if (tid < 32) MISC[tid] = 0u;
    __syncthreads();
    XcdBarrier bar; bar.bar = nullptr; bar.x = 0; bar.st = nullptr;
    int lo, hi;
    { const Args& a = fresh_args(); unsigned* barw = (unsigned*)(a.ws + WS_CTL) + CW_BAR; bar.bar = barw; lo = a.ph_lo; hi = a.ph_hi;
      if (MK_N_LAUNCHES == 1) bar = xcd_barrier_post(barw, MISC + 8); }
#ifndef PHASE_MASK
#define PHASE_MASK 0xFFFFu
#endif
#define PM(j) (((PHASE_MASK) >> (j)) & 1)
#define IN(k) (lo <= (k) && (k) < hi)
#define SEAM(k) do { if (MK_N_LAUNCHES == 1 && IN((k) + 1)) { XcdBarrier b2_ = bar; asm volatile("" : "+s"(b2_.bar)); xcd_barrier(b2_, wv); } } while (0)
#ifndef MIX_MASK
#define MIX_MASK 7
#endif
#define WSP(T, off) ((T*)(a.ws + (off)))
#define WLP(off) ((const bf16*)(a.ws + WS_W + (size_t)l * WL_STRIDE + (off)))

    if (PM(10) && IN(0)) { const Args& a = fresh_args(); ph_ada(a, lds, G, wg, wv); __syncthreads(); ph_weights(a, lds, G, wg, wv); SEAM(0); }
    if (PM(11) && IN(1)) { const Args& a = fresh_args(); ph_ln<0>(a, 0, false, lds, G, wg, wv); SEAM(1); }
#pragma unroll 1
    for (int l = 0; l < NL; ++l) {
        const bool last = (l == NL - 1); const int pb = 3 + l * 10; const int npan = last ? 64 : 72;
        if (PM(0) && IN(pb + 0)) {
            const Args& a = fresh_args();
            SchedIn S{WSP(const bf16, WS_HL), WLP(WL_IN), G, wg, last};
            EpiIn E{WSP(bf16, WS_R1), WSP(bf16, WS_ZT), WSP(const float, WS_ROPE), WSP(const float, WS_ROPE) + 2048 * 32};
            gemm_phase(lds, S, E, wv); SEAM(pb + 0);
        }
        if (PM(1) && IN(pb + 1)) {
            if (MIX_MASK & 1) {
                const Args& a = fresh_args();
                const float lam = WSP(const float, WS_LAM)[l]; const float osc = 1.0f - (0.8f - 0.6f * expf(-0.3f * (float)l));
                const float* subg = a.in[I_SUBLN] + l * 128;
                const bf16* Zb = WSP(const bf16, WS_R1); float* O1b = WSP(float, WS_R2); bf16* Yb = WSP(bf16, WS_Y);
                const int nun = last ? 256 : 288;
                for (int u = wg; u < nun; u += G) {
                    int qrow0, crow0, lrow0, nt, h;
                    if (u < 256) { const int b = u >> 5; h = (u >> 3) & 3; qrow0 = b * 2048 + (u & 7) * 256; crow0 = RL + b * 256; lrow0 = b * 2048; nt = 36; }
                    else { const int q = u - 256, b = q >> 2; h = q & 3; qrow0 = RL + b * 256; crow0 = qrow0; lrow0 = 0; nt = 4; }
                    attn_pass<0>(Zb, O1b, qrow0, crow0, lrow0, 4, nt, h, (LAS char*)lds, wv);
                    attn_pass<1>(Zb, O1b, qrow0, crow0, lrow0, 4, nt, h, (LAS char*)lds, wv);
                    attn_combine(O1b, Yb, qrow0, h, lam, osc, subg, wv);
                }
                __syncthreads();
            }
            if (MIX_MASK & 2) { const Args& a = fresh_args(); SchedFourier S{WSP(const bf16, WS_FLAT), WSP(const bf16, WS_FCTX), WSP(const bf16, WS_ZT), G, (wg + 128) % G, last}; EpiStoreBf16 E{WSP(bf16, WS_Y), YC}; gemm_phase(lds, S, E, wv); }
            __syncthreads();
            if (MIX_MASK & 4) { const Args& a = fresh_args(); ph_prep(a, l, last, lds, G, (wg + 64) % G, wv); }
            SEAM(pb + 1);
        }
        if (PM(2) && IN(pb + 2)) { const Args& a = fresh_args(); SchedP S{WSP(const bf16, WS_Y), WLP(WL_P), G, wg, npan}; EpiStoreBf16 E{WSP(bf16, WS_R2), PC}; gemm_phase(lds, S, E, wv); SEAM(pb + 2); }
        if (PM(3) && IN(pb + 3)) { const Args& a = fresh_args(); SchedGate S{WSP(const bf16, WS_HL), WLP(WL_G), G, wg, npan}; EpiGate E{WSP(const bf16, WS_R2), WSP(bf16, WS_R1), a.in[I_BGATE] + l * 4096}; gemm_phase(lds, S, E, wv); SEAM(pb + 3); }
        if (PM(4) && IN(pb + 4)) { const Args& a = fresh_args(); SchedWo S{WSP(const bf16, WS_R1), WLP(WL_O), G, wg, npan}; EpiF32 E{WSP(float, WS_R2), D}; gemm_phase(lds, S, E, wv); SEAM(pb + 4); }
        if (PM(5) && IN(pb + 5)) { const Args& a = fresh_args(); ph_ln<1>(a, l, last, lds, G, wg, wv); SEAM(pb + 5); }
        if (PM(6) && IN(pb + 6)) { const Args& a = fresh_args(); ph_topk(a, last, lds, G, wg, wv); SEAM(pb + 6); }
        if (PM(7) && IN(pb + 7)) { const Args& a = fresh_args(); SchedE1 S{WSP(const bf16, WS_HL), WLP(WL_GU), WSP(const int, WS_IDX), G, wg, last ? 128 : 144}; EpiSwiglu E{WSP(bf16, WS_R1)}; gemm_phase(lds, S, E, wv); SEAM(pb + 7); }
        if (PM(8) && IN(pb + 8)) { const Args& a = fresh_args(); SchedE2 S{WSP(const bf16, WS_R1), WLP(WL_D), G, wg, last ? 128 : 144}; EpiDown E{WSP(bf16, WS_R2 + 72 * MiB), WSP(const float, WS_GV)}; gemm_phase(lds, S, E, wv); SEAM(pb + 8); }
        if (PM(9) && IN(pb + 9)) { const Args& a = fresh_args(); ph_ln<2>(a, l, last, lds, G, wg, wv); if (!last) SEAM(pb + 9); }
    }
#undef IN
#undef SEAM
}

extern "C" void kernel_launch(void* const* d_in, const int* in_sizes, int n_in, void* d_out, int out_size, void* d_ws, size_t ws_size, hipStream_t stream) {
    static int grid = 0;
    if (grid == 0) {
        if (n_in != 32 || in_sizes[0] != RL * D || out_size != RL * D || ws_size < WS_END) { fprintf(stderr, "kernel_launch: unexpected shapes (n_in %d, in0 %d, out %d, ws %zu < %zu)\n", n_in, n_in > 0 ? in_sizes[0] : -1, out_size, ws_size, (size_t)WS_END); grid = -1; return; }
        int dev = 0, cus = 0, per_cu = 0;
        if (hipGetDevice(&dev) != hipSuccess || hipDeviceGetAttribute(&cus, hipDeviceAttributeMultiprocessorCount, dev) != hipSuccess) { grid = -1; return; }
        if (hipFuncSetAttribute((const void*)fwd_kernel, hipFuncAttributeMaxDynamicSharedMemorySize, LDS_BYTES) != hipSuccess) { fprintf(stderr, "kernel_launch: hipFuncSetAttribute failed\n"); grid = -1; return; }
        if (hipOccupancyMaxActiveBlocksPerMultiprocessor(&per_cu, (const void*)fwd_kernel, 512, LDS_BYTES) != hipSuccess || per_cu < 1) fprintf(stderr, "kernel_launch: occupancy query says %d\n", per_cu);
        (void)hipGetLastError();
        grid = cus;
    }
    if (grid < 0) return;
    if (hipMemsetAsync((char*)d_ws + WS_CTL, 0, CTL_ZERO_BYTES, stream) != hipSuccess) return;
    Args a{};
    for (int i = 0; i < 32; ++i) a.in[i] = (const float*)d_in[i];
    a.out = (float*)d_out; a.ws = (unsigned char*)d_ws;
#if MK_N_LAUNCHES == 1
    a.ph_lo = 0; a.ph_hi = NPH;
    hipLaunchKernelGGL(fwd_kernel, dim3(grid), dim3(512), LDS_BYTES, stream, a);
#else
    for (int p = 0; p < NPH; ++p) { if (p == 2) continue; a.ph_lo = p; a.ph_hi = p + 1; hipLaunchKernelGGL(fwd_kernel, dim3(grid), dim3(512), LDS_BYTES, stream, a); }
#endif
    const hipError_t le = hipPeekAtLastError();
    if (le != hipSuccess) fprintf(stderr, "kernel_launch: launch failed: %s\n", hipGetErrorName(le));
}
```

Baseline: 6.037 ms.

## Move spatial-gating chunk matmul to bf16 MFMA and vectorize LN, conv, router phases

The spatial-gating chunk mix in the prep phase was a scalar fp32 loop reading weights from global memory. It now stages the normalized values transposed in LDS as bf16 and runs the 128x128 mix with MFMA, using weights pre-converted to bf16 in a new workspace slot. The short conv is rewritten with 8-wide vector loads. The LayerNorm phases process two rows per wave, use DPP-based reductions and a ballot-driven MoE gather, and reuse the modulated activations for the router logits. A REP_MASK macro for repeating phases during timing is added, off by default. Using bf16 for the spatial weights and activations lowers precision.

```diff
diff --git a/kernel.hip b/kernel.hip
--- a/kernel.hip
+++ b/kernel.hip
@@ -31,6 +31,7 @@
 constexpr size_t WS_CTL = 0, CTL_ZERO_BYTES = 1 * MiB;
 constexpr size_t WS_ADA = 1 * MiB;
 constexpr size_t WS_LAM = 2 * MiB;
+constexpr size_t WS_WSPB = 2 * MiB + 4096;
 constexpr size_t WS_ROPE = 3 * MiB;
 constexpr size_t WS_FCTX = 4 * MiB;
 constexpr size_t WS_AFF = 5 * MiB;
@@ -635,19 +636,40 @@
     }
 }
 
+__device__ __forceinline__ float dpp_row_sum(float v) {
+    v += __int_as_float(__builtin_amdgcn_update_dpp(0, __float_as_int(v), 0xB1, 0xF, 0xF, true));
+    v += __int_as_float(__builtin_amdgcn_update_dpp(0, __float_as_int(v), 0x4E, 0xF, 0xF, true));
+    v += __int_as_float(__builtin_amdgcn_update_dpp(0, __float_as_int(v), 0x141, 0xF, 0xF, true));
+    v += __int_as_float(__builtin_amdgcn_update_dpp(0, __float_as_int(v), 0x140, 0xF, 0xF, true));
+    return v;
+}
+__device__ __forceinline__ float dpp_row_max(float v) {
+    v = fmaxf(v, __int_as_float(__builtin_amdgcn_update_dpp(0, __float_as_int(v), 0xB1, 0xF, 0xF, true)));
+    v = fmaxf(v, __int_as_float(__builtin_amdgcn_update_dpp(0, __float_as_int(v), 0x4E, 0xF, 0xF, true)));
+    v = fmaxf(v, __int_as_float(__builtin_amdgcn_update_dpp(0, __float_as_int(v), 0x141, 0xF, 0xF, true)));
+    v = fmaxf(v, __int_as_float(__builtin_amdgcn_update_dpp(0, __float_as_int(v), 0x140, 0xF, 0xF, true)));
+    return v;
+}
+__device__ __forceinline__ float wave_sum_fast(float v) {
+    v = dpp_row_sum(v);
+    const float r0 = __int_as_float(__builtin_amdgcn_readlane(__float_as_int(v), 0)), r1 = __int_as_float(__builtin_amdgcn_readlane(__float_as_int(v), 16));
+    const float r2 = __int_as_float(__builtin_amdgcn_readlane(__float_as_int(v), 32)), r3 = __int_as_float(__builtin_amdgcn_readlane(__float_as_int(v), 48));
+    return (r0 + r1) + (r2 + r3);
+}
 __device__ __forceinline__ void row_stats(const f32x4 (&v)[4], float& mean, float& rstd) {
     float s = 0.f;
 #pragma unroll
     for (int j = 0; j < 4; ++j) s += (v[j][0] + v[j][1]) + (v[j][2] + v[j][3]);
-    mean = wave_sum(s) * (1.f / D); float q = 0.f;
+    mean = wave_sum_fast(s) * (1.f / D); float q = 0.f;
 #pragma unroll
     for (int j = 0; j < 4; ++j) { const f32x4 d = v[j] - mean; q += (d[0] * d[0] + d[1] * d[1]) + (d[2] * d[2] + d[3] * d[3]); }
-    rstd = 1.0f / sqrtf(wave_sum(q) * (1.f / D) + LN_EPS);
-}
-__device__ __forceinline__ void store_h(bf16* HLrow, const f32x4 (&v)[4], float mean, float rstd, const float* shift, const float* scale, int lane) {
+    rstd = 1.0f / sqrtf(wave_sum_fast(q) * (1.f / D) + LN_EPS);
+}
+template <bool WANT>
+__device__ __forceinline__ void store_h(bf16* HLrow, const f32x4 (&v)[4], float mean, float rstd, const float* shift, const float* scale, int lane, f32x4 (&hv)[4]) {
 #pragma unroll
     for (int j = 0; j < 4; ++j) { const int c = 4 * lane + 256 * j; const f32x4 sh = *(const f32x4*)(shift + c), sc = *(const f32x4*)(scale + c);
-        const f32x4 h = (v[j] - mean) * rstd * (sc + 1.f) + sh; u32x2 w; w.x = cvt_pk_bf16(h[0], h[1]); w.y = cvt_pk_bf16(h[2], h[3]); *(u32x2*)(HLrow + c) = w; }
+        const f32x4 h = (v[j] - mean) * rstd * (sc + 1.f) + sh; u32x2 w; w.x = cvt_pk_bf16(h[0], h[1]); w.y = cvt_pk_bf16(h[2], h[3]); *(u32x2*)(HLrow + c) = w; if (WANT) hv[j] = h; }
 }
 template <int MODE>
 __device__ __forceinline__ void ph_ln(const Args& a, int l, bool last, LAS unsigned char* lds, int G, int wg, int wv) {
@@ -660,68 +682,89 @@
         __syncthreads();
     }
     const int nrows = (MODE != 0 && last) ? RL : R;
-    for (int row = gw; row < nrows; row += NGW) {
-        const int bc = row < RL ? (row >> 11) : 8;
-        f32x4 v[4]; float mean, rstd;
+    for (int row0 = gw * 2; row0 < nrows; row0 += NGW * 2) {
+        const int bc = row0 < RL ? (row0 >> 11) : 8;
+        f32x4 v[2][4]; float mean[2], rstd[2];
         if (MODE == 0) {
-            const float* src = row < RL ? a.in[I_X] + (size_t)row * D : a.in[I_CTX] + (size_t)(row - RL) * D;
-#pragma unroll
-            for (int j = 0; j < 4; ++j) { v[j] = *(const f32x4*)(src + 4 * lane + 256 * j); *(f32x4*)(X + (size_t)row * D + 4 * lane + 256 * j) = v[j]; }
-            row_stats(v, mean, rstd);
-            const float* ad = ADA + (size_t)(0 * 9 + bc) * 6144;
-            store_h(HL + (size_t)row * D, v, mean, rstd, ad, ad + 1024, lane);
+#pragma unroll
+            for (int rr = 0; rr < 2; ++rr) { const int row = row0 + rr; const float* src = row < RL ? a.in[I_X] + (size_t)row * D : a.in[I_CTX] + (size_t)(row - RL) * D;
+#pragma unroll
+                for (int j = 0; j < 4; ++j) { v[rr][j] = *(const f32x4*)(src + 4 * lane + 256 * j); *(f32x4*)(X + (size_t)row * D + 4 * lane + 256 * j) = v[rr][j]; } }
+            const float* ad = ADA + (size_t)(0 * 9 + bc) * 6144; f32x4 hv[4];
+#pragma unroll
+            for (int rr = 0; rr < 2; ++rr) { row_stats(v[rr], mean[rr], rstd[rr]); store_h<false>(HL + (size_t)(row0 + rr) * D, v[rr], mean[rr], rstd[rr], ad, ad + 1024, lane, hv); }
         } else {
             const float* ad = ADA + (size_t)(l * 9 + bc) * 6144;
             const float* gate = ad + (MODE == 1 ? 2048 : 5120);
             if (MODE == 1) {
-                const float* T = (const float*)(a.ws + WS_R2) + (size_t)row * D;
-#pragma unroll
-                for (int j = 0; j < 4; ++j) { const int c = 4 * lane + 256 * j; v[j] = *(const f32x4*)(X + (size_t)row * D + c) * DN_ALPHA + *(const f32x4*)(gate + c) * *(const f32x4*)(T + c); }
+                f32x4 tv[2][4];
+#pragma unroll
+                for (int rr = 0; rr < 2; ++rr) { const float* T = (const float*)(a.ws + WS_R2) + (size_t)(row0 + rr) * D;
+#pragma unroll
+                    for (int j = 0; j < 4; ++j) { const int c = 4 * lane + 256 * j; v[rr][j] = *(const f32x4*)(X + (size_t)(row0 + rr) * D + c); tv[rr][j] = *(const f32x4*)(T + c); } }
+#pragma unroll
+                for (int j = 0; j < 4; ++j) { const f32x4 gt = *(const f32x4*)(gate + 4 * lane + 256 * j);
+#pragma unroll
+                    for (int rr = 0; rr < 2; ++rr) v[rr][j] = v[rr][j] * DN_ALPHA + gt * tv[rr][j]; }
             } else {
-                const int* INV = (const int*)(a.ws + WS_INV) + (size_t)row * 16; const bf16* YE = (const bf16*)(a.ws + WS_R2 + 72 * MiB);
-                const int myinv = lane < 16 ? INV[lane] : -1;
-                f32x4 mo[4];
-#pragma unroll
-                for (int j = 0; j < 4; ++j) mo[j] = (f32x4){0.f, 0.f, 0.f, 0.f};
-                for (int e = 0; e < 16; ++e) { const int r = __shfl(myinv, e);
-                    if (r >= 0) {
-#pragma unroll
-                        for (int j = 0; j < 4; ++j) { const u32x2 w = *(const u32x2*)(YE + (size_t)r * 1024 + 4 * lane + 256 * j); mo[j][0] += bflo(w.x); mo[j][1] += bfhi(w.x); mo[j][2] += bflo(w.y); mo[j][3] += bfhi(w.y); }
+                const bf16* YE = (const bf16*)(a.ws + WS_R2 + 72 * MiB);
+                f32x4 mo[2][4];
+#pragma unroll
+                for (int rr = 0; rr < 2; ++rr) {
+#pragma unroll
+                    for (int j = 0; j < 4; ++j) { v[rr][j] = *(const f32x4*)(X + (size_t)(row0 + rr) * D + 4 * lane + 256 * j); mo[rr][j] = (f32x4){0.f, 0.f, 0.f, 0.f}; } }
+                const int* INV = (const int*)(a.ws + WS_INV) + (size_t)row0 * 16;
+                const int myinv = lane < 32 ? INV[lane] : -1;
+                unsigned long long mask = __ballot(myinv >= 0);
+                while (mask) { const int src = __builtin_ctzll(mask); mask &= mask - 1; const int r = __builtin_amdgcn_readlane(myinv, src);
+                    u32x2 w[4];
+#pragma unroll
+                    for (int j = 0; j < 4; ++j) w[j] = *(const u32x2*)(YE + (size_t)r * 1024 + 4 * lane + 256 * j);
+                    if (src < 16) {
+#pragma unroll
+                        for (int j = 0; j < 4; ++j) { mo[0][j][0] += bflo(w[j].x); mo[0][j][1] += bfhi(w[j].x); mo[0][j][2] += bflo(w[j].y); mo[0][j][3] += bfhi(w[j].y); }
+                    } else {
+#pragma unroll
+                        for (int j = 0; j < 4; ++j) { mo[1][j][0] += bflo(w[j].x); mo[1][j][1] += bfhi(w[j].x); mo[1][j][2] += bflo(w[j].y); mo[1][j][3] += bfhi(w[j].y); }
                     } }
 #pragma unroll
-                for (int j = 0; j < 4; ++j) { const int c = 4 * lane + 256 * j; v[j] = *(const f32x4*)(X + (size_t)row * D + c) * DN_ALPHA + *(const f32x4*)(gate + c) * mo[j]; }
+                for (int j = 0; j < 4; ++j) { const f32x4 gt = *(const f32x4*)(gate + 4 * lane + 256 * j);
+#pragma unroll
+                    for (int rr = 0; rr < 2; ++rr) v[rr][j] = v[rr][j] * DN_ALPHA + gt * mo[rr][j]; }
             }
-            row_stats(v, mean, rstd);
+#pragma unroll
+            for (int rr = 0; rr < 2; ++rr) row_stats(v[rr], mean[rr], rstd[rr]);
             const float* g = a.in[MODE == 1 ? I_LN1G : I_LN2G] + l * D; const float* b = a.in[MODE == 1 ? I_LN1B : I_LN2B] + l * D;
 #pragma unroll
-            for (int j = 0; j < 4; ++j) { const int c = 4 * lane + 256 * j; v[j] = (v[j] - mean) * rstd * *(const f32x4*)(g + c) + *(const f32x4*)(b + c); *(f32x4*)(X + (size_t)row * D + c) = v[j];
-                if (MODE == 2 && last) *(f32x4*)(a.out + (size_t)row * D + c) = v[j]; }
+            for (int j = 0; j < 4; ++j) { const int c = 4 * lane + 256 * j; const f32x4 gg = *(const f32x4*)(g + c), bb = *(const f32x4*)(b + c);
+#pragma unroll
+                for (int rr = 0; rr < 2; ++rr) { v[rr][j] = (v[rr][j] - mean[rr]) * rstd[rr] * gg + bb; *(f32x4*)(X + (size_t)(row0 + rr) * D + c) = v[rr][j];
+                    if (MODE == 2 && last) *(f32x4*)(a.out + (size_t)(row0 + rr) * D + c) = v[rr][j]; } }
             if (MODE == 1 || !last) {
-                row_stats(v, mean, rstd);
                 const float* ad2 = MODE == 1 ? ad + 3072 : ADA + (size_t)((l + 1) * 9 + bc) * 6144;
-                store_h(HL + (size_t)row * D, v, mean, rstd, ad2, ad2 + 1024, lane);
-                if (MODE == 1) {
-                    float lg[16];
-#pragma unroll
-                    for (int e = 0; e < 16; ++e) lg[e] = 0.f;
-#pragma unroll
-                    for (int j = 0; j < 4; ++j) { const int c = 4 * lane + 256 * j; const f32x4 sh = *(const f32x4*)(ad2 + c), sc = *(const f32x4*)(ad2 + 1024 + c);
-                        const f32x4 h = (v[j] - mean) * rstd * (sc + 1.f) + sh;
-#pragma unroll
-                        for (int e = 0; e < 16; ++e) { const f32x4 w = *(const LAS f32x4*)(wr_l + e * D + c); lg[e] += (h[0] * w[0] + h[1] * w[1]) + (h[2] * w[2] + h[3] * w[3]); } }
-                    float mx = -1e30f;
-#pragma unroll
-                    for (int e = 0; e < 16; ++e) { lg[e] = wave_sum(lg[e]); mx = fmaxf(mx, lg[e]); }
-                    float se = 0.f;
-#pragma unroll
-                    for (int e = 0; e < 16; ++e) { lg[e] = expf(lg[e] - mx); se += lg[e]; }
-                    float mine = 0.f;
-#pragma unroll
-                    for (int e = 0; e < 16; ++e) mine = (lane == e) ? lg[e] : mine;
-                    float* AFF = (float*)(a.ws + WS_AFF);
-                    if (lane < 16) {
-                        if (row < RL) AFF[((size_t)(row >> 11) * 16 + lane) * 2048 + (row & 2047)] = mine / se;
-                        else { const int rc = row - RL; AFF[(size_t)8 * 16 * 2048 + ((size_t)(rc >> 8) * 16 + lane) * 256 + (rc & 255)] = mine / se; }
+#pragma unroll
+                for (int rr = 0; rr < 2; ++rr) row_stats(v[rr], mean[rr], rstd[rr]);
+#pragma unroll
+                for (int rr = 0; rr < 2; ++rr) {
+                    f32x4 hv[4];
+                    store_h<MODE == 1>(HL + (size_t)(row0 + rr) * D, v[rr], mean[rr], rstd[rr], ad2, ad2 + 1024, lane, hv);
+                    if (MODE == 1) {
+                        float lg[16];
+#pragma unroll
+                        for (int e = 0; e < 16; ++e) { float s_ = 0.f;
+#pragma unroll
+                            for (int j = 0; j < 4; ++j) { const f32x4 w = *(const LAS f32x4*)(wr_l + e * D + 4 * lane + 256 * j); s_ += (hv[j][0] * w[0] + hv[j][1] * w[1]) + (hv[j][2] * w[2] + hv[j][3] * w[3]); }
+                            lg[e] = dpp_row_sum(s_); }
+                        float m_ = 0.f;
+#pragma unroll
+                        for (int e = 0; e < 16; ++e) m_ = ((lane & 15) == e) ? lg[e] : m_;
+                        m_ += __shfl_xor(m_, 16); m_ += __shfl_xor(m_, 32);
+                        const float mx = dpp_row_max(m_), ex = expf(m_ - mx), se = dpp_row_sum(ex);
+                        float* AFF = (float*)(a.ws + WS_AFF); const int row = row0 + rr;
+                        if (lane < 16) {
+                            if (row < RL) AFF[((size_t)(row >> 11) * 16 + lane) * 2048 + (row & 2047)] = ex / se;
+                            else { const int rc = row - RL; AFF[(size_t)8 * 16 * 2048 + ((size_t)(rc >> 8) * 16 + lane) * 256 + (rc & 255)] = ex / se; }
+                        }
                     }
                 }
             }
@@ -786,51 +829,93 @@
     }
 }
 
+constexpr int VT_LD = 136;
 __device__ __forceinline__ void ph_prep(const Args& a, int l, bool last, LAS unsigned char* lds, int G, int wg, int wv) {
-    const int tid = tid_opaque(wv), lane = tid & 63, wave = __builtin_amdgcn_readfirstlane(tid >> 6);
+    const int tid = tid_opaque(wv), lane = tid & 63, wave = __builtin_amdgcn_readfirstlane(tid >> 6), fr = lane & 15, fq = lane >> 4;
     const bf16* Z = (const bf16*)(a.ws + WS_R1); bf16* Y = (bf16*)(a.ws + WS_Y);
-    LAS float* vln = (LAS float*)lds;
+    const bf16* Wb = (const bf16*)(a.ws + WS_WSPB) + (size_t)l * 4 * 128 * 128;
+    LAS bf16* vT = (LAS bf16*)lds;
     const int nch = last ? 128 : 144;
     for (int ck = wg; ck < nch; ck += G) {
         const int r0 = ck * 128;
         {
-            const f32x4 g = *(const f32x4*)(a.in[I_SGUG] + l * 256 + 4 * lane), bb = *(const f32x4*)(a.in[I_SGUB] + l * 256 + 4 * lane);
-            for (int i = 0; i < 16; ++i) { const int r = wave * 16 + i; const u32x2 w = *(const u32x2*)(Z + (size_t)(r0 + r) * ZC + 256 + 4 * lane);
-                f32x4 x = {bflo(w.x), bfhi(w.x), bflo(w.y), bfhi(w.y)};
-                const float mean = wave_sum((x[0] + x[1]) + (x[2] + x[3])) * (1.f / 256.f); x = x - mean;
-                const float var = wave_sum((x[0] * x[0] + x[1] * x[1]) + (x[2] * x[2] + x[3] * x[3])) * (1.f / 256.f);
-                const float rstd = 1.0f / sqrtf(var + LN_EPS);
-                *(LAS f32x4*)(vln + r * 256 + 4 * lane) = x * rstd * g + bb; }
+            float g[4], bb[4];
+#pragma unroll
+            for (int i = 0; i < 4; ++i) { g[i] = a.in[I_SGUG][l * 256 + lane + 64 * i]; bb[i] = a.in[I_SGUB][l * 256 + lane + 64 * i]; }
+#pragma unroll 2
+            for (int i2 = 0; i2 < 8; ++i2) { const int q = wave * 16 + i2 * 2;
+                float x[2][4];
+#pragma unroll
+                for (int rr = 0; rr < 2; ++rr)
+#pragma unroll
+                    for (int i = 0; i < 4; ++i) x[rr][i] = bf2f(Z[(size_t)(r0 + q + rr) * ZC + 256 + lane + 64 * i]);
+#pragma unroll
+                for (int rr = 0; rr < 2; ++rr) {
+                    const float mean = wave_sum_fast((x[rr][0] + x[rr][1]) + (x[rr][2] + x[rr][3])) * (1.f / 256.f);
+#pragma unroll
+                    for (int i = 0; i < 4; ++i) x[rr][i] -= mean;
+                    const float var = wave_sum_fast((x[rr][0] * x[rr][0] + x[rr][1] * x[rr][1]) + (x[rr][2] * x[rr][2] + x[rr][3] * x[rr][3])) * (1.f / 256.f);
+                    const float rstd = 1.0f / sqrtf(var + LN_EPS);
+#pragma unroll
+                    for (int i = 0; i < 4; ++i) x[rr][i] = x[rr][i] * rstd * g[i] + bb[i];
+                }
+#pragma unroll
+                for (int i = 0; i < 4; ++i) *(LAS unsigned*)(vT + (lane + 64 * i) * VT_LD + q) = cvt_pk_bf16(x[0][i], x[1][i]);
+            }
         }
         __syncthreads();
         {
-            const int g = wave & 3, ph = wave >> 2, c = g * 64 + lane;
-            const float* W = a.in[I_WSP] + ((size_t)(l * 4 + g) * 128) * 128; const float* bsp = a.in[I_BSP] + (l * 4 + g) * 128;
-            for (int pb = 0; pb < 16; ++pb) {
-                const int p0 = ph * 64 + pb * 4; float acc[4] = {0.f, 0.f, 0.f, 0.f};
-                for (int q = 0; q < 128; q += 4) {
-                    f32x4 w4[4];
-#pragma unroll
-                    for (int i = 0; i < 4; ++i) w4[i] = *(const f32x4*)(W + (size_t)(p0 + i) * 128 + q);
-#pragma unroll
-                    for (int qq = 0; qq < 4; ++qq) { const float vq = vln[(q + qq) * 256 + c];
-#pragma unroll
-                        for (int i = 0; i < 4; ++i) acc[i] += w4[i][qq] * vq; }
-                }
-#pragma unroll
-                for (int i = 0; i < 4; ++i) { const int p = p0 + i; const float uu = bf2f(Z[(size_t)(r0 + p) * ZC + c]);
-                    Y[(size_t)(r0 + p) * YC + c] = f2bf(uu * (acc[i] + bsp[p])); }
+            const int g = wave & 3, ph = wave >> 2;
+            f32x4 acc[4][4];
+#pragma unroll
+            for (int ct = 0; ct < 4; ++ct)
+#pragma unroll
+                for (int pt = 0; pt < 4; ++pt) acc[ct][pt] = (f32x4){0.f, 0.f, 0.f, 0.f};
+            const bf16* Wg = Wb + (size_t)(g * 128 + ph * 64 + fr) * 128 + fq * 8;
+            const LAS bf16* vA = vT + (g * 64 + fr) * VT_LD + fq * 8;
+#pragma unroll
+            for (int kk = 0; kk < 4; ++kk) {
+                bf16x8 af[4], bfm[4];
+#pragma unroll
+                for (int ct = 0; ct < 4; ++ct) af[ct] = *(const LAS bf16x8*)(vA + ct * 16 * VT_LD + kk * 32);
+#pragma unroll
+                for (int pt = 0; pt < 4; ++pt) bfm[pt] = *(const bf16x8*)(Wg + pt * 16 * 128 + kk * 32);
+#pragma unroll
+                for (int ct = 0; ct < 4; ++ct)
+#pragma unroll
+                    for (int pt = 0; pt < 4; ++pt) acc[ct][pt] = __builtin_amdgcn_mfma_f32_16x16x32_bf16(af[ct], bfm[pt], acc[ct][pt], 0, 0, 0);
             }
+            const float* bsp = a.in[I_BSP] + (l * 4 + g) * 128;
+#pragma unroll
+            for (int pt = 0; pt < 4; ++pt) { const int p = ph * 64 + pt * 16 + fr; const float bias = bsp[p]; const size_t row = (size_t)(r0 + p);
+#pragma unroll
+                for (int ct = 0; ct < 4; ++ct) { const int c = g * 64 + ct * 16 + 4 * fq; const u32x2 uw = *(const u32x2*)(Z + row * ZC + c);
+                    u32x2 o; o.x = cvt_pk_bf16(bflo(uw.x) * (acc[ct][pt][0] + bias), bfhi(uw.x) * (acc[ct][pt][1] + bias)); o.y = cvt_pk_bf16(bflo(uw.y) * (acc[ct][pt][2] + bias), bfhi(uw.y) * (acc[ct][pt][3] + bias));
+                    *(u32x2*)(Y + row * YC + c) = o; } }
         }
         {
-            const int c = tid & 255, h0 = (tid >> 8) * 64; const int seqlen = r0 < RL ? 2048 : 256;
-            const float w0 = a.in[I_CONVW][(l * 3 + 0) * 256 + c], w1 = a.in[I_CONVW][(l * 3 + 1) * 256 + c], w2 = a.in[I_CONVW][(l * 3 + 2) * 256 + c];
-            auto yv = [&](int row) -> float { return bf2f(Z[(size_t)row * ZC + 768 + c]) * bf2f(Z[(size_t)row * ZC + 1024 + c]); };
-            const int rs = r0 + h0;
-            float prev = (rs % seqlen) != 0 ? yv(rs - 1) : 0.f, cur = yv(rs);
-            for (int i = 0; i < 64; ++i) { const int row = rs + i; const float nxt = ((row + 1) % seqlen) != 0 ? yv(row + 1) : 0.f;
-                const float gb = bf2f(Z[(size_t)row * ZC + 512 + c]);
-                Y[(size_t)row * YC + 256 + c] = f2bf(gb * (w0 * prev + w1 * cur + w2 * nxt)); prev = cur; cur = nxt; }
+            const int c0 = (tid & 31) * 8, rr0 = tid >> 5; const int seqlen = r0 < RL ? 2048 : 256;
+            float w0[8], w1[8], w2[8];
+#pragma unroll
+            for (int j = 0; j < 8; ++j) { w0[j] = a.in[I_CONVW][(l * 3 + 0) * 256 + c0 + j]; w1[j] = a.in[I_CONVW][(l * 3 + 1) * 256 + c0 + j]; w2[j] = a.in[I_CONVW][(l * 3 + 2) * 256 + c0 + j]; }
+            for (int ps = 0; ps < 8; ++ps) { const int row = r0 + ps * 16 + rr0; const bf16* zr = Z + (size_t)row * ZC;
+                const bool hp = (row % seqlen) != 0, hn = ((row + 1) % seqlen) != 0;
+                float yc[8], yp[8], yn[8], gbv[8], t0[8], t1[8];
+                unpack8(*(const u32x4*)(zr + 768 + c0), t0); unpack8(*(const u32x4*)(zr + 1024 + c0), t1);
+#pragma unroll
+                for (int j = 0; j < 8; ++j) yc[j] = t0[j] * t1[j];
+                if (hp) { unpack8(*(const u32x4*)(zr - ZC + 768 + c0), t0); unpack8(*(const u32x4*)(zr - ZC + 1024 + c0), t1); }
+#pragma unroll
+                for (int j = 0; j < 8; ++j) yp[j] = hp ? t0[j] * t1[j] : 0.f;
+                if (hn) { unpack8(*(const u32x4*)(zr + ZC + 768 + c0), t0); unpack8(*(const u32x4*)(zr + ZC + 1024 + c0), t1); }
+#pragma unroll
+                for (int j = 0; j < 8; ++j) yn[j] = hn ? t0[j] * t1[j] : 0.f;
+                unpack8(*(const u32x4*)(zr + 512 + c0), gbv);
+                f32x4 o0, o1;
+#pragma unroll
+                for (int j = 0; j < 4; ++j) { o0[j] = gbv[j] * (w0[j] * yp[j] + w1[j] * yc[j] + w2[j] * yn[j]); o1[j] = gbv[4 + j] * (w0[4 + j] * yp[4 + j] + w1[4 + j] * yc[4 + j] + w2[4 + j] * yn[4 + j]); }
+                *(u32x4*)(Y + (size_t)row * YC + 256 + c0) = pack8(o0, o1);
+            }
         }
         __syncthreads();
     }
@@ -909,6 +994,10 @@
             FL[i] = f2bf(v * sL); }
         for (int i = wg * 512 + tid; i < 256 * 512; i += G * 512) { const int k1 = i >> 9, kk = i & 511; const int n = kk & 255, m = ((k1 * n) & 255) * 8;
             const float v = kk < 256 ? ct[m] : -ct[(m + 1536) & 2047]; FC[i] = f2bf(v * sC); }
+    }
+    {
+        bf16* wb = (bf16*)(a.ws + WS_WSPB);
+        for (int i = wg * 512 + tid; i < NL * 4 * 128 * 128; i += G * 512) wb[i] = f2bf(a.in[I_WSP][i]);
     }
     {
         float* rc = (float*)(a.ws + WS_ROPE); float* rs = rc + 2048 * 32;
@@ -962,10 +1051,14 @@
 #ifndef MIX_MASK
 #define MIX_MASK 7
 #endif
+#ifndef REP_MASK
+#define REP_MASK 0
+#endif
+#define REPS(j) for (int rep_ = 0; rep_ < 1 + (((REP_MASK) >> (j)) & 1); ++rep_)
 #define WSP(T, off) ((T*)(a.ws + (off)))
 #define WLP(off) ((const bf16*)(a.ws + WS_W + (size_t)l * WL_STRIDE + (off)))
 
-    if (PM(10) && IN(0)) { const Args& a = fresh_args(); ph_ada(a, lds, G, wg, wv); __syncthreads(); ph_weights(a, lds, G, wg, wv); SEAM(0); }
+    if (PM(10) && IN(0)) { REPS(10) { const Args& a = fresh_args(); ph_ada(a, lds, G, wg, wv); __syncthreads(); ph_weights(a, lds, G, wg, wv); } SEAM(0); }
     if (PM(11) && IN(1)) { const Args& a = fresh_args(); ph_ln<0>(a, 0, false, lds, G, wg, wv); SEAM(1); }
 #pragma unroll 1
     for (int l = 0; l < NL; ++l) {
@@ -974,10 +1067,10 @@
             const Args& a = fresh_args();
             SchedIn S{WSP(const bf16, WS_HL), WLP(WL_IN), G, wg, last};
             EpiIn E{WSP(bf16, WS_R1), WSP(bf16, WS_ZT), WSP(const float, WS_ROPE), WSP(const float, WS_ROPE) + 2048 * 32};
-            gemm_phase(lds, S, E, wv); SEAM(pb + 0);
+            REPS(0) gemm_phase(lds, S, E, wv); SEAM(pb + 0);
         }
         if (PM(1) && IN(pb + 1)) {
-            if (MIX_MASK & 1) {
+            if (MIX_MASK & 1) REPS(12) {
                 const Args& a = fresh_args();
                 const float lam = WSP(const float, WS_LAM)[l]; const float osc = 1.0f - (0.8f - 0.6f * expf(-0.3f * (float)l));
                 const float* subg = a.in[I_SUBLN] + l * 128;
@@ -993,18 +1086,18 @@
                 }
                 __syncthreads();
             }
-            if (MIX_MASK & 2) { const Args& a = fresh_args(); SchedFourier S{WSP(const bf16, WS_FLAT), WSP(const bf16, WS_FCTX), WSP(const bf16, WS_ZT), G, (wg + 128) % G, last}; EpiStoreBf16 E{WSP(bf16, WS_Y), YC}; gemm_phase(lds, S, E, wv); }
+            if (MIX_MASK & 2) { const Args& a = fresh_args(); SchedFourier S{WSP(const bf16, WS_FLAT), WSP(const bf16, WS_FCTX), WSP(const bf16, WS_ZT), G, (wg + 128) % G, last}; EpiStoreBf16 E{WSP(bf16, WS_Y), YC}; REPS(13) gemm_phase(lds, S, E, wv); }
             __syncthreads();
-            if (MIX_MASK & 4) { const Args& a = fresh_args(); ph_prep(a, l, last, lds, G, (wg + 64) % G, wv); }
+            if (MIX_MASK & 4) REPS(14) { const Args& a = fresh_args(); ph_prep(a, l, last, lds, G, (wg + 64) % G, wv); }
             SEAM(pb + 1);
         }
-        if (PM(2) && IN(pb + 2)) { const Args& a = fresh_args(); SchedP S{WSP(const bf16, WS_Y), WLP(WL_P), G, wg, npan}; EpiStoreBf16 E{WSP(bf16, WS_R2), PC}; gemm_phase(lds, S, E, wv); SEAM(pb + 2); }
-        if (PM(3) && IN(pb + 3)) { const Args& a = fresh_args(); SchedGate S{WSP(const bf16, WS_HL), WLP(WL_G), G, wg, npan}; EpiGate E{WSP(const bf16, WS_R2), WSP(bf16, WS_R1), a.in[I_BGATE] + l * 4096}; gemm_phase(lds, S, E, wv); SEAM(pb + 3); }
-        if (PM(4) && IN(pb + 4)) { const Args& a = fresh_args(); SchedWo S{WSP(const bf16, WS_R1), WLP(WL_O), G, wg, npan}; EpiF32 E{WSP(float, WS_R2), D}; gemm_phase(lds, S, E, wv); SEAM(pb + 4); }
+        if (PM(2) && IN(pb + 2)) { const Args& a = fresh_args(); SchedP S{WSP(const bf16, WS_Y), WLP(WL_P), G, wg, npan}; EpiStoreBf16 E{WSP(bf16, WS_R2), PC}; REPS(2) gemm_phase(lds, S, E, wv); SEAM(pb + 2); }
+        if (PM(3) && IN(pb + 3)) { const Args& a = fresh_args(); SchedGate S{WSP(const bf16, WS_HL), WLP(WL_G), G, wg, npan}; EpiGate E{WSP(const bf16, WS_R2), WSP(bf16, WS_R1), a.in[I_BGATE] + l * 4096}; REPS(3) gemm_phase(lds, S, E, wv); SEAM(pb + 3); }
+        if (PM(4) && IN(pb + 4)) { const Args& a = fresh_args(); SchedWo S{WSP(const bf16, WS_R1), WLP(WL_O), G, wg, npan}; EpiF32 E{WSP(float, WS_R2), D}; REPS(4) gemm_phase(lds, S, E, wv); SEAM(pb + 4); }
         if (PM(5) && IN(pb + 5)) { const Args& a = fresh_args(); ph_ln<1>(a, l, last, lds, G, wg, wv); SEAM(pb + 5); }
-        if (PM(6) && IN(pb + 6)) { const Args& a = fresh_args(); ph_topk(a, last, lds, G, wg, wv); SEAM(pb + 6); }
-        if (PM(7) && IN(pb + 7)) { const Args& a = fresh_args(); SchedE1 S{WSP(const bf16, WS_HL), WLP(WL_GU), WSP(const int, WS_IDX), G, wg, last ? 128 : 144}; EpiSwiglu E{WSP(bf16, WS_R1)}; gemm_phase(lds, S, E, wv); SEAM(pb + 7); }
-        if (PM(8) && IN(pb + 8)) { const Args& a = fresh_args(); SchedE2 S{WSP(const bf16, WS_R1), WLP(WL_D), G, wg, last ? 128 : 144}; EpiDown E{WSP(bf16, WS_R2 + 72 * MiB), WSP(const float, WS_GV)}; gemm_phase(lds, S, E, wv); SEAM(pb + 8); }
+        if (PM(6) && IN(pb + 6)) { const Args& a = fresh_args(); REPS(6) ph_topk(a, last, lds, G, wg, wv); SEAM(pb + 6); }
+        if (PM(7) && IN(pb + 7)) { const Args& a = fresh_args(); SchedE1 S{WSP(const bf16, WS_HL), WLP(WL_GU), WSP(const int, WS_IDX), G, wg, last ? 128 : 144}; EpiSwiglu E{WSP(bf16, WS_R1)}; REPS(7) gemm_phase(lds, S, E, wv); SEAM(pb + 7); }
+        if (PM(8) && IN(pb + 8)) { const Args& a = fresh_args(); SchedE2 S{WSP(const bf16, WS_R1), WLP(WL_D), G, wg, last ? 128 : 144}; EpiDown E{WSP(bf16, WS_R2 + 72 * MiB), WSP(const float, WS_GV)}; REPS(8) gemm_phase(lds, S, E, wv); SEAM(pb + 8); }
         if (PM(9) && IN(pb + 9)) { const Args& a = fresh_args(); ph_ln<2>(a, l, last, lds, G, wg, wv); if (!last) SEAM(pb + 9); }
     }
 #undef IN
```

Result: faster. 5.175 ms (-14.3%).
